# Kernel optimization log

Hardware: AMD Instinct MI355X
Metric: run time of the kernel (lower is better)

## Reference

```python
"""Hybrid diffusion / flow-matching backbone over latent tokens with a context prefix.

Inputs:
  x      (BATCH, SEQ, D_MODEL)      noisy latent tokens, flattened grid (row = t // GRID_W, col = t % GRID_W)
  c      (BATCH, D_MODEL)           conditioning vector (timestep + pooled condition)
  ctx    (BATCH, CTX_LEN, D_MODEL)  context tokens (un-noised prefix of the same trunk)
  c_ctx  (D_MODEL,)                 learned constant modulation vector for context tokens
  plus per-layer weights.
Output:
  (BATCH, SEQ, D_MODEL) latent stream after DEPTH layers and a final RMSNorm.

Layer i uses token mixer (i mod 3): 0 = gated GQA with QK-RMSNorm and 2-D axial rotary,
1 = gated 2-D neighbourhood attention with relative position bias, 2 = gated multi-head
latent attention with a decoupled 2-D rotary key. Each layer is one adaLN-modulated,
pre-RMSNorm, gated-residual sub-layer; the mixer branch carries a SiLU gate path.
"""
import jax, jax.numpy as jnp
from jax import lax

D_MODEL = 1024
BATCH = 4
SEQ = 8192
DEPTH = 4

GRID_W = 64
CTX_LEN = 256
N_MIXERS = 3
Q_BLOCK = 128
ROPE_THETA = 10000.0
NORM_EPS = 1e-6

GQA_HEAD_DIM = 128
GQA_HEADS = D_MODEL // GQA_HEAD_DIM
GQA_KV_HEADS = GQA_HEADS // 4
GQA_GROUP = GQA_HEADS // GQA_KV_HEADS
GQA_WIDTH = GQA_HEADS * GQA_HEAD_DIM
GQA_KV_WIDTH = GQA_KV_HEADS * GQA_HEAD_DIM
GQA_PROJ = 2 * GQA_WIDTH + 2 * GQA_KV_WIDTH

NA_HEAD_DIM = 64
NA_HEADS = D_MODEL // NA_HEAD_DIM
NA_WIDTH = NA_HEADS * NA_HEAD_DIM
NA_KH = 8
NA_KW = 16
NA_PROJ = 4 * NA_WIDTH

MLA_HEADS = 8
MLA_Q_LORA = 512
MLA_KV_LORA = 256
MLA_NOPE = 128
MLA_ROPE = 64
MLA_V = 128
MLA_WIDTH = MLA_HEADS * MLA_V
MLA_PROJ = MLA_Q_LORA + MLA_KV_LORA + MLA_ROPE + MLA_WIDTH


def rms_norm(x, g):
    xf = x.astype(jnp.float32)
    y = xf * lax.rsqrt(jnp.mean(xf * xf, axis=-1, keepdims=True) + NORM_EPS)
    return (y * g.astype(jnp.float32)).astype(x.dtype)


def axial_rope_tables(n_tok, rot_dim):
    n_freq = rot_dim // 4
    inv = ROPE_THETA ** (-jnp.arange(n_freq, dtype=jnp.float32) / n_freq)
    t = jnp.arange(n_tok)
    row = (t // GRID_W).astype(jnp.float32)
    col = (t % GRID_W).astype(jnp.float32)
    ang_r = row[:, None] * inv
    ang_c = col[:, None] * inv
    ang = jnp.concatenate([ang_r, ang_r, ang_c, ang_c], axis=-1)
    return jnp.cos(ang), jnp.sin(ang)


def apply_axial_rope(x, cos, sin):
    n_freq = x.shape[-1] // 4
    bshape = (cos.shape[0],) + (1,) * (x.ndim - 3) + (cos.shape[1],)
    xs = x.reshape(x.shape[:-1] + (2, 2, n_freq))
    rot = jnp.concatenate([-xs[..., 1:2, :], xs[..., 0:1, :]], axis=-2).reshape(x.shape)
    return x * cos.reshape(bshape).astype(x.dtype) + rot * sin.reshape(bshape).astype(x.dtype)


def blocked_attention(q, k, v, scale):
    b, n_q = q.shape[:2]
    nb = n_q // Q_BLOCK
    qb = jnp.moveaxis(q.reshape((b, nb, Q_BLOCK) + q.shape[2:]), 1, 0)

    def one_block(q_blk):
        s = jnp.einsum('bqkgd,bnkd->bkgqn', q_blk, k, preferred_element_type=jnp.float32) * scale
        p = jax.nn.softmax(s, axis=-1).astype(v.dtype)
        return jnp.einsum('bkgqn,bnkd->bqkgd', p, v)

    o = lax.map(one_block, qb)
    return jnp.moveaxis(o, 0, 1).reshape((b, n_q) + o.shape[3:])


def gqa_axial_mixer(h_lat, h_ctx, w_in, q_g, k_g, w_out, cos, sin, need_ctx):
    def project(h):
        b, n = h.shape[:2]
        q, k, v, g = jnp.split(h @ w_in, [GQA_WIDTH, GQA_WIDTH + GQA_KV_WIDTH, GQA_WIDTH + 2 * GQA_KV_WIDTH], axis=-1)
        q = rms_norm(q.reshape(b, n, GQA_KV_HEADS, GQA_GROUP, GQA_HEAD_DIM), q_g)
        k = rms_norm(k.reshape(b, n, GQA_KV_HEADS, GQA_HEAD_DIM), k_g)
        v = v.reshape(b, n, GQA_KV_HEADS, GQA_HEAD_DIM)
        return q, k, v, g

    q_l, k_l, v_l, g_l = project(h_lat)
    q_c, k_c, v_c, g_c = project(h_ctx)
    q_l = apply_axial_rope(q_l, cos, sin)
    k_l = apply_axial_rope(k_l, cos, sin)
    scale = GQA_HEAD_DIM ** -0.5
    o_l = blocked_attention(q_l, jnp.concatenate([k_c, k_l], axis=1), jnp.concatenate([v_c, v_l], axis=1), scale)
    y_l = (o_l.reshape(h_lat.shape[:2] + (GQA_WIDTH,)) * jax.nn.silu(g_l)) @ w_out
    if not need_ctx:
        return y_l, None
    o_c = blocked_attention(q_c, k_c, v_c, scale)
    y_c = (o_c.reshape(h_ctx.shape[:2] + (GQA_WIDTH,)) * jax.nn.silu(g_c)) @ w_out
    return y_l, y_c


def neighbourhood_mixer(h_lat, h_ctx, w_in, rpb, w_out, need_ctx):
    b, n = h_lat.shape[:2]
    rows = n // GRID_W
    kh = min(NA_KH, rows)
    kw = NA_KW

    def project(h):
        q, k, v, g = jnp.split(h @ w_in, [NA_WIDTH, 2 * NA_WIDTH, 3 * NA_WIDTH], axis=-1)
        sh = h.shape[:2] + (NA_HEADS, NA_HEAD_DIM)
        return q.reshape(sh), k.reshape(sh), v.reshape(sh), g

    q_l, k_l, v_l, g_l = project(h_lat)
    q_c, k_c, v_c, g_c = project(h_ctx)
    grid = (b, rows, GRID_W, NA_HEADS, NA_HEAD_DIM)
    qg, kg, vg = q_l.reshape(grid), k_l.reshape(grid), v_l.reshape(grid)
    scale = NA_HEAD_DIM ** -0.5
    row_start = jnp.clip(jnp.arange(rows) - kh // 2, 0, rows - kh)
    col_idx = jnp.clip(jnp.arange(GRID_W) - kw // 2, 0, GRID_W - kw)[:, None] + jnp.arange(kw)
    col_off = col_idx - jnp.arange(GRID_W)[:, None] + (NA_KW - 1)

    def row_block(r):
        rs = row_start[r]
        q_r = lax.dynamic_index_in_dim(qg, r, axis=1, keepdims=False)
        k_win = lax.dynamic_slice_in_dim(kg, rs, kh, axis=1)[:, :, col_idx]
        v_win = lax.dynamic_slice_in_dim(vg, rs, kh, axis=1)[:, :, col_idx]
        row_off = rs + jnp.arange(kh) - r + (NA_KH - 1)
        bias = rpb[:, row_off[None, :, None], col_off[:, None, :]]
        s_loc = jnp.einsum('bqhd,biqjhd->bhqij', q_r, k_win, preferred_element_type=jnp.float32) * scale + bias
        s_ctx = jnp.einsum('bqhd,bchd->bhqc', q_r, k_c, preferred_element_type=jnp.float32) * scale
        s = jnp.concatenate([s_loc.reshape(b, NA_HEADS, GRID_W, kh * kw), s_ctx], axis=-1)
        p = jax.nn.softmax(s, axis=-1).astype(v_l.dtype)
        p_loc = p[..., :kh * kw].reshape(b, NA_HEADS, GRID_W, kh, kw)
        p_ctx = p[..., kh * kw:]
        return jnp.einsum('bhqij,biqjhd->bqhd', p_loc, v_win) + jnp.einsum('bhqc,bchd->bqhd', p_ctx, v_c)

    o = lax.map(row_block, jnp.arange(rows))
    o = jnp.moveaxis(o, 0, 1).reshape(b, n, NA_WIDTH)
    y_l = (o * jax.nn.silu(g_l)) @ w_out
    if not need_ctx:
        return y_l, None
    o_c = blocked_attention(q_c[:, :, :, None, :], k_c, v_c, scale)
    y_c = (o_c.reshape(h_ctx.shape[:2] + (NA_WIDTH,)) * jax.nn.silu(g_c)) @ w_out
    return y_l, y_c


def mla_mixer(h_lat, h_ctx, w_in, q_g, kv_g, w_uq, w_ukv, w_out, cos, sin, need_ctx):
    def project(h, use_rope):
        b, n = h.shape[:2]
        c_q, c_kv, k_r, g = jnp.split(h @ w_in, [MLA_Q_LORA, MLA_Q_LORA + MLA_KV_LORA, MLA_Q_LORA + MLA_KV_LORA + MLA_ROPE], axis=-1)
        q = (rms_norm(c_q, q_g) @ w_uq).reshape(b, n, MLA_HEADS, MLA_NOPE + MLA_ROPE)
        kv = (rms_norm(c_kv, kv_g) @ w_ukv).reshape(b, n, MLA_HEADS, MLA_NOPE + MLA_V)
        q_nope, q_rope = q[..., :MLA_NOPE], q[..., MLA_NOPE:]
        k_nope, v = kv[..., :MLA_NOPE], kv[..., MLA_NOPE:]
        k_r = k_r[:, :, None, :]
        if use_rope:
            q_rope = apply_axial_rope(q_rope, cos, sin)
            k_r = apply_axial_rope(k_r, cos, sin)
        q = jnp.concatenate([q_nope, q_rope], axis=-1)
        k = jnp.concatenate([k_nope, jnp.broadcast_to(k_r, (b, n, MLA_HEADS, MLA_ROPE))], axis=-1)
        return q, k, v, g

    q_l, k_l, v_l, g_l = project(h_lat, True)
    q_c, k_c, v_c, g_c = project(h_ctx, False)
    scale = (MLA_NOPE + MLA_ROPE) ** -0.5
    o_l = blocked_attention(q_l[:, :, :, None, :], jnp.concatenate([k_c, k_l], axis=1), jnp.concatenate([v_c, v_l], axis=1), scale)
    y_l = (o_l.reshape(h_lat.shape[:2] + (MLA_WIDTH,)) * jax.nn.silu(g_l)) @ w_out
    if not need_ctx:
        return y_l, None
    o_c = blocked_attention(q_c[:, :, :, None, :], k_c, v_c, scale)
    y_c = (o_c.reshape(h_ctx.shape[:2] + (MLA_WIDTH,)) * jax.nn.silu(g_c)) @ w_out
    return y_l, y_c


def setup_inputs(seed: int = 0) -> dict:
    key = jax.random.key(seed)
    ks = jax.random.split(key, 24)
    f32 = jnp.float32
    D = D_MODEL
    n_a = len(range(0, DEPTH, N_MIXERS))
    n_b = len(range(1, DEPTH, N_MIXERS))
    n_c = len(range(2, DEPTH, N_MIXERS))

    def dense(k, shape):
        return jax.random.normal(k, shape, f32) * shape[-2] ** -0.5

    def gain(k, shape):
        return 1.0 + 0.05 * jax.random.normal(k, shape, f32)

    return {
        'x': jax.random.normal(ks[0], (BATCH, SEQ, D), f32),
        'c': jax.random.normal(ks[1], (BATCH, D), f32),
        'ctx': jax.random.normal(ks[2], (BATCH, CTX_LEN, D), f32),
        'c_ctx': jax.random.normal(ks[3], (D,), f32),
        'mod_w': 0.5 * dense(ks[4], (DEPTH, D, 3 * D)),
        'mod_b': 0.01 * jax.random.normal(ks[5], (DEPTH, 3 * D), f32),
        'norm_g': gain(ks[6], (DEPTH, D)),
        'final_g': gain(ks[7], (D,)),
        'ga_w_in': dense(ks[8], (n_a, D, GQA_PROJ)),
        'ga_q_g': gain(ks[9], (n_a, GQA_HEAD_DIM)),
        'ga_k_g': gain(ks[10], (n_a, GQA_HEAD_DIM)),
        'ga_w_out': dense(ks[11], (n_a, GQA_WIDTH, D)),
        'na_w_in': dense(ks[12], (n_b, D, NA_PROJ)),
        'na_rpb': 0.1 * jax.random.normal(ks[13], (n_b, NA_HEADS, 2 * NA_KH - 1, 2 * NA_KW - 1), f32),
        'na_w_out': dense(ks[14], (n_b, NA_WIDTH, D)),
        'mla_w_in': dense(ks[15], (n_c, D, MLA_PROJ)),
        'mla_q_g': gain(ks[16], (n_c, MLA_Q_LORA)),
        'mla_kv_g': gain(ks[17], (n_c, MLA_KV_LORA)),
        'mla_w_uq': dense(ks[18], (n_c, MLA_Q_LORA, MLA_HEADS * (MLA_NOPE + MLA_ROPE))),
        'mla_w_ukv': dense(ks[19], (n_c, MLA_KV_LORA, MLA_HEADS * (MLA_NOPE + MLA_V))),
        'mla_w_out': dense(ks[20], (n_c, MLA_WIDTH, D)),
    }


def reference(x, c, ctx, c_ctx, mod_w, mod_b, norm_g, final_g,
              ga_w_in, ga_q_g, ga_k_g, ga_w_out,
              na_w_in, na_rpb, na_w_out,
              mla_w_in, mla_q_g, mla_kv_g, mla_w_uq, mla_w_ukv, mla_w_out):
    n_lat = x.shape[1]
    cos_a, sin_a = axial_rope_tables(n_lat, GQA_HEAD_DIM)
    cos_m, sin_m = axial_rope_tables(n_lat, MLA_ROPE)
    xc = ctx
    for i in range(DEPTH):
        kind, j = i % N_MIXERS, i // N_MIXERS
        need_ctx = i < DEPTH - 1
        shift, scale, gate = jnp.split(jax.nn.silu(c) @ mod_w[i] + mod_b[i], 3, axis=-1)
        shift_c, scale_c, gate_c = jnp.split(jax.nn.silu(c_ctx) @ mod_w[i] + mod_b[i], 3, axis=-1)
        h = rms_norm(x, norm_g[i]) * (1.0 + scale[:, None]) + shift[:, None]
        hc = rms_norm(xc, norm_g[i]) * (1.0 + scale_c) + shift_c
        if kind == 0:
            y, yc = gqa_axial_mixer(h, hc, ga_w_in[j], ga_q_g[j], ga_k_g[j], ga_w_out[j], cos_a, sin_a, need_ctx)
        elif kind == 1:
            y, yc = neighbourhood_mixer(h, hc, na_w_in[j], na_rpb[j], na_w_out[j], need_ctx)
        else:
            y, yc = mla_mixer(h, hc, mla_w_in[j], mla_q_g[j], mla_kv_g[j], mla_w_uq[j], mla_w_ukv[j], mla_w_out[j], cos_m, sin_m, need_ctx)
        x = x + gate[:, None] * y
        if need_ctx:
            xc = xc + gate_c * yc
    return rms_norm(x, final_g)
```

## Files before the change

### kernel.hip

```cpp
#include <hip/hip_runtime.h>
#include <hip/hip_cooperative_groups.h>
#include <cstdio>
#include <cstring>
namespace cg = cooperative_groups;

#define LAS __attribute__((address_space(3)))
typedef unsigned short bf16_t;
typedef short bf16x8 __attribute__((ext_vector_type(8)));
typedef short s16x4 __attribute__((ext_vector_type(4)));
typedef float f32x4 __attribute__((ext_vector_type(4)));
typedef float f32x16 __attribute__((ext_vector_type(16)));
typedef unsigned u32x4 __attribute__((ext_vector_type(4)));
typedef unsigned u32x2 __attribute__((ext_vector_type(2)));

constexpr int NB = 4, SEQ = 8192, CTX = 256, DM = 1024, TPB = SEQ + CTX, T = NB * TPB;
constexpr int DEPTH = 4;
constexpr float EPS = 1e-6f;
constexpr int NTHREADS = 512;
constexpr int LDS_BYTES = 131072;

constexpr size_t OFF_XSC = 0;
constexpr size_t OFF_HB = OFF_XSC + (size_t)NB * CTX * DM * 4;
constexpr size_t OFF_PJ = OFF_HB + (size_t)T * DM * 2;
constexpr size_t OFF_QM = OFF_PJ + (size_t)T * 4096 * 2;
constexpr size_t OFF_W = OFF_QM + (size_t)T * 1536 * 2;
constexpr size_t W_GA_IN = 0, W_GA_OUT = W_GA_IN + 2ull * 2560 * 1024, W_NA_IN = W_GA_OUT + 2ull * 1024 * 1024, W_NA_OUT = W_NA_IN + 4096ull * 1024,
                 W_ML_IN = W_NA_OUT + 1024ull * 1024, W_ML_UQ = W_ML_IN + 2048ull * 1024, W_ML_UKV = W_ML_UQ + 1536ull * 512, W_ML_OUT = W_ML_UKV + 2048ull * 256,
                 W_END = W_ML_OUT + 1024ull * 1024;
constexpr size_t OFF_MODP = OFF_W + W_END * 2;
constexpr size_t OFF_MOD = OFF_MODP + 16ull * 4 * 5 * 3072 * 4;
constexpr size_t OFF_TABA = OFF_MOD + 4ull * 5 * 3072 * 4;
constexpr size_t OFF_TABM = OFF_TABA + 128ull * 32 * 8;
constexpr size_t OFF_BAR = OFF_TABM + 128ull * 16 * 8;
constexpr size_t WS_END = OFF_BAR + 3456ull * 4;

struct Op { int type, i0, i1, i2; unsigned long long a, b, o; };
enum { OP_PRE = 0, OP_MODFIN, OP_NORM, OP_GEMM_BF, OP_GEMM_RES, OP_GQA_POST, OP_ATT_GQA, OP_ATT_NA, OP_MLA_POST1, OP_MLA_POST2, OP_ATT_MLA, OP_FINAL, OP_GEMM_BF_NOSYNC };
enum { IN_X = 0, IN_C, IN_CTX, IN_CCTX, IN_MODW, IN_MODB, IN_NORMG, IN_FINALG, IN_GA_WIN, IN_GA_QG, IN_GA_KG, IN_GA_WOUT, IN_NA_WIN, IN_NA_RPB, IN_NA_WOUT,
       IN_ML_WIN, IN_ML_QG, IN_ML_KVG, IN_ML_WUQ, IN_ML_WUKV, IN_ML_WOUT, N_IN };
struct Params { const float* in[N_IN]; float* out; char* ws; };
#define KAS __attribute__((address_space(4)))
typedef const KAS Params* KP;

#ifndef PROBE_DUP
#define PROBE_DUP 0
#endif
constexpr int MAXOPS = 64;
struct Prog { Op ops[MAXOPS]; int n; };
constexpr void prog_add1(Prog& P, int type, int i0, int i1, int i2, size_t a, size_t b, size_t o) { Op& q = P.ops[P.n++]; q.type = type; q.i0 = i0; q.i1 = i1; q.i2 = i2; q.a = a; q.b = b; q.o = o; }
constexpr void prog_add(Prog& P, int type, int i0, int i1, int i2, size_t a, size_t b, size_t o) {
  const bool gemm = type == OP_GEMM_BF || type == OP_GEMM_BF_NOSYNC;
  if ((PROBE_DUP & 1) && gemm) prog_add1(P, OP_GEMM_BF, i0, i1, i2, a, b, o);
  if ((PROBE_DUP & 2) && type == OP_ATT_GQA) prog_add1(P, type, i0, 1, i2, a, b, o);
  if ((PROBE_DUP & 4) && type == OP_ATT_MLA) prog_add1(P, type, i0, 1, i2, a, b, o);
  if ((PROBE_DUP & 8) && type == OP_ATT_NA) prog_add1(P, type, i0, 1, i2, a, b, o);
  if ((PROBE_DUP & 16) && type == OP_NORM) prog_add1(P, type, i0, i1, i2, a, b, o);
  prog_add1(P, type, i0, i1, i2, a, b, o);
}
constexpr Prog make_prog() {
  Prog P{}; P.n = 0;
  const size_t W = OFF_W, hb = OFF_HB, pj = OFF_PJ, qm = OFF_QM;
  prog_add(P, OP_PRE, 0, 0, 0, 0, 0, 0);
  prog_add(P, OP_MODFIN, 0, 0, 0, 0, 0, 0);
  for (int i = 0; i < DEPTH; ++i) {
    const int kind = i % 3, j = i / 3, need_ctx = i < DEPTH - 1;
    prog_add(P, OP_NORM, i, 0, 0, 0, 0, 0);
    if (kind == 0) {
      prog_add(P, OP_GEMM_BF, 2560, 1024, 1024, hb, W + 2 * (W_GA_IN + (size_t)j * 2560 * 1024), pj);
      prog_add(P, OP_GQA_POST, j, 0, 0, 0, 0, 0);
      prog_add(P, OP_ATT_GQA, need_ctx, 0, 0, 0, 0, 0);
      prog_add(P, OP_GEMM_RES, i, 0, 2560, pj + 2 * 1536, W + 2 * (W_GA_OUT + (size_t)j * 1024 * 1024), 0);
    } else if (kind == 1) {
      prog_add(P, OP_GEMM_BF, 4096, 1024, 1024, hb, W + 2 * W_NA_IN, pj);
      prog_add(P, OP_ATT_NA, need_ctx, 0, 0, 0, 0, 0);
      prog_add(P, OP_GEMM_RES, i, 0, 4096, pj + 2 * 3072, W + 2 * W_NA_OUT, 0);
    } else {
      prog_add(P, OP_GEMM_BF, 2048, 1024, 1024, hb, W + 2 * W_ML_IN, pj);
      prog_add(P, OP_MLA_POST1, 0, 0, 0, 0, 0, 0);
      prog_add(P, OP_GEMM_BF_NOSYNC, 1536, 512, 2048, pj, W + 2 * W_ML_UQ, qm);
      prog_add(P, OP_GEMM_BF, 2048, 256, 2048, pj + 2 * 512, W + 2 * W_ML_UKV, pj + (size_t)T * 2048 * 2);
      prog_add(P, OP_MLA_POST2, 0, 0, 0, 0, 0, 0);
      prog_add(P, OP_ATT_MLA, need_ctx, 0, 0, 0, 0, 0);
      prog_add(P, OP_GEMM_RES, i, 0, 2048, pj + 2 * 832, W + 2 * W_ML_OUT, 0);
    }
  }
  prog_add(P, OP_FINAL, 0, 0, 0, 0, 0, 0);
  return P;
}
__device__ const Prog PROG = make_prog();

struct WDesc { int in_idx; int K, N, Npad, tile0; unsigned src_off, dst_off; int pad_; };
constexpr int NWD = 10;
struct WTab { WDesc d[NWD]; int ntiles; };
constexpr WTab make_wtab() {
  WTab t{}; int nt = 0, wi = 0;
  auto addw = [&](int in_idx, size_t src_off, size_t dst, int K, int N, int Npad) { WDesc& w = t.d[wi++]; w.in_idx = in_idx; w.src_off = (unsigned)src_off; w.dst_off = (unsigned)dst; w.K = K; w.N = N; w.Npad = Npad; w.tile0 = nt; w.pad_ = 0; nt += (K / 64) * (Npad / 64); };
  addw(IN_GA_WIN, 0, W_GA_IN, 1024, 2560, 2560); addw(IN_GA_WIN, 1024ull * 2560, W_GA_IN + 2560ull * 1024, 1024, 2560, 2560);
  addw(IN_GA_WOUT, 0, W_GA_OUT, 1024, 1024, 1024); addw(IN_GA_WOUT, 1024ull * 1024, W_GA_OUT + 1024ull * 1024, 1024, 1024, 1024);
  addw(IN_NA_WIN, 0, W_NA_IN, 1024, 4096, 4096); addw(IN_NA_WOUT, 0, W_NA_OUT, 1024, 1024, 1024);
  addw(IN_ML_WIN, 0, W_ML_IN, 1024, 1856, 2048); addw(IN_ML_WUQ, 0, W_ML_UQ, 512, 1536, 1536); addw(IN_ML_WUKV, 0, W_ML_UKV, 256, 2048, 2048); addw(IN_ML_WOUT, 0, W_ML_OUT, 1024, 1024, 1024);
  t.ntiles = nt; return t;
}
__device__ const WTab WTAB = make_wtab();

__device__ const float INV_A[32] = {1.000000000e+00f, 7.498942614e-01f, 5.623413324e-01f, 4.216965139e-01f, 3.162277639e-01f, 2.371373773e-01f, 1.778279394e-01f, 1.333521307e-01f, 1.000000015e-01f, 7.498941571e-02f, 5.623413250e-02f, 4.216965288e-02f, 3.162277490e-02f, 2.371373773e-02f, 1.778279431e-02f, 1.333521493e-02f, 9.999999776e-03f, 7.498941850e-03f, 5.623413250e-03f, 4.216964822e-03f, 3.162277630e-03f, 2.371373586e-03f, 1.778279431e-03f, 1.333521446e-03f, 1.000000047e-03f, 7.498942432e-04f, 5.623413017e-04f, 4.216965172e-04f, 3.162277571e-04f, 2.371373703e-04f, 1.778279402e-04f, 1.333521504e-04f};
__device__ const float INV_M[16] = {1.000000000e+00f, 5.623413324e-01f, 3.162277639e-01f, 1.778279394e-01f, 1.000000015e-01f, 5.623413250e-02f, 3.162277490e-02f, 1.778279431e-02f, 9.999999776e-03f, 5.623413250e-03f, 3.162277630e-03f, 1.778279431e-03f, 1.000000047e-03f, 5.623413017e-04f, 3.162277571e-04f, 1.778279402e-04f};

__device__ __forceinline__ float bf2f(short b) { return __uint_as_float(((unsigned)(unsigned short)b) << 16); }
__device__ __forceinline__ unsigned cvtpk(float lo, float hi) { unsigned r; asm volatile("v_cvt_pk_bf16_f32 %0, %1, %2" : "=v"(r) : "v"(lo), "v"(hi)); return r; }
__device__ __forceinline__ bf16x8 pack8(const float* v) { u32x4 w = {cvtpk(v[0], v[1]), cvtpk(v[2], v[3]), cvtpk(v[4], v[5]), cvtpk(v[6], v[7])}; return *reinterpret_cast<bf16x8*>(&w); }
__device__ __forceinline__ float silu_f(float g) { return g * __builtin_amdgcn_rcpf(1.f + __builtin_amdgcn_exp2f(-g * 1.4426950408889634f)); }
__device__ __forceinline__ float wave_sum(float v) {
#pragma unroll
  for (int o = 32; o >= 1; o >>= 1) v += __shfl_xor(v, o);
  return v;
}
__device__ __forceinline__ const float* res_src(KP p, int layer, int row) {
  const int b = row / TPB, j = row - b * TPB;
  if (j < CTX) return (layer == 0 ? p->in[IN_CTX] : (const float*)(p->ws + OFF_XSC)) + ((size_t)b * CTX + j) * DM;
  return (layer == 0 ? p->in[IN_X] : (const float*)p->out) + ((size_t)b * SEQ + (j - CTX)) * DM;
}

namespace pg8 {
constexpr int BM = 256, BK = 64, HALF = 128, HTB = HALF * BK * 2, STAGE_BYTES = 8 * HTB, NXCD = 8, WGM = 8;
__device__ __forceinline__ int lds_byte(int r, int c) { const int st = (r >> 4) * 2 + (c >> 5), rr = r & 15, cc = c & 31, ob = rr * 64 + cc * 2; return st * 1024 + (ob ^ (((ob >> 9) & 1) << 5)); }
__device__ __forceinline__ void stage_rc(int b, int& R, int& C) { const int st = b / 1024, sb = b % 1024, swz = sb ^ (((sb >> 9) & 1) << 5); R = (st >> 1) * 16 + swz / 64; C = (st & 1) * 32 + (swz % 64) / 2; }
__device__ __forceinline__ int perm32(int rho) { const int n = rho >> 4, i = rho & 15; return 8 * (i >> 2) + 4 * n + (i & 3); }
struct Unit { int pm, pn; };
struct Gemm { const bf16_t* A; const bf16_t* Bt; int M, N, K, lda; };
struct StaticOrder {
  int nM, nN, nwg, G, c;
  __device__ void init(int M, int N, int G_, int c_) { nM = M / BM; nN = N / BM; nwg = nM * nN; G = G_; c = c_; }
  __device__ bool next(int i, Unit& u) const {
    const long L = (long)i * G + c; if (L >= nwg) return false;
    int wgid = (int)L; { const int q = nwg / NXCD, r = nwg % NXCD, xcd = wgid % NXCD, off = wgid / NXCD; wgid = (xcd < r ? xcd * (q + 1) : r * (q + 1) + (xcd - r) * q) + off; }
    const int nig = WGM * nN, gid = wgid / nig, fm = gid * WGM, gsz = (nM - fm) < WGM ? (nM - fm) : WGM;
    u.pm = fm + ((wgid % nig) % gsz); u.pn = (wgid % nig) / gsz; return true;
  }
};
struct EpiBf16 {
  static constexpr bool PERM = true;
  bf16_t* O; int ldc;
  __device__ __forceinline__ void operator()(const f32x4 (&acc)[2][2][4][2], const Unit& u, int wr, int wc, int fr, int fq) const {
    const int row0 = u.pm * BM + wr * 64 + fr, col0 = u.pn * BM + wc * 32 + 8 * fq;
#pragma unroll
    for (int ai = 0; ai < 2; ++ai)
#pragma unroll
      for (int m = 0; m < 4; ++m) { bf16_t* rowp = O + (size_t)(row0 + ai * HALF + m * 16) * ldc + col0;
#pragma unroll
        for (int bj = 0; bj < 2; ++bj) { const f32x4 v0 = acc[ai][bj][m][0], v1 = acc[ai][bj][m][1];
          u32x4 w; w.x = cvtpk(v0[0], v0[1]); w.y = cvtpk(v0[2], v0[3]); w.z = cvtpk(v1[0], v1[1]); w.w = cvtpk(v1[2], v1[3]);
          *(u32x4*)(rowp + bj * HALF) = w; } }
  }
};
struct EpiResid {
  static constexpr bool PERM = false;
  const float* res_lat; const float* res_ctx; float* out_lat; float* out_ctx; const float* mod;
  __device__ __forceinline__ void operator()(const f32x4 (&acc)[2][2][4][2], const Unit& u, int wr, int wc, int fr, int fq) const {
    const int b = u.pm / 33, lt = u.pm - b * 33;
    const float* rb; float* ob; const float* g;
    if (lt == 0) { rb = res_ctx + (size_t)b * CTX * DM; ob = out_ctx + (size_t)b * CTX * DM; g = mod + 4 * 3072 + 2048; }
    else { const size_t o = ((size_t)b * SEQ + (size_t)(lt - 1) * 256) * DM; rb = res_lat + o; ob = out_lat + o; g = mod + b * 3072 + 2048; }
    const int lr0 = wr * 64 + fr, col0 = u.pn * BM + wc * 32 + 4 * fq;
    f32x4 gv[2][2];
#pragma unroll
    for (int bj = 0; bj < 2; ++bj)
#pragma unroll
      for (int n = 0; n < 2; ++n) gv[bj][n] = *(const f32x4*)(g + col0 + bj * HALF + n * 16);
#pragma unroll
    for (int ai = 0; ai < 2; ++ai)
#pragma unroll
      for (int m = 0; m < 4; ++m) { const size_t ro = (size_t)(lr0 + ai * HALF + m * 16) * DM + col0;
#pragma unroll
        for (int bj = 0; bj < 2; ++bj)
#pragma unroll
          for (int n = 0; n < 2; ++n) { const f32x4 r = *(const f32x4*)(rb + ro + bj * HALF + n * 16);
            *(f32x4*)(ob + ro + bj * HALF + n * 16) = r + gv[bj][n] * acc[ai][bj][m][n]; } }
  }
};

template <class Epi>
__device__ __forceinline__ void gemm_phase(LAS unsigned char* lds, const Gemm g, const StaticOrder& S, const Epi& E, const int tid) {
  const int wid = __builtin_amdgcn_readfirstlane(tid >> 6), lane = tid & 63, wr = wid >> 2, wc = wid & 3, fr = lane & 15, fq = lane >> 4;
  const int K = g.K, nt = K / BK, lda = g.lda;
  unsigned voffA[2], voffB[2];
#pragma unroll
  for (int i = 0; i < 2; ++i) { int R, C; stage_rc(tid * 16 + i * 8192, R, C); const int Rb = Epi::PERM ? ((R & ~31) + perm32(R & 31)) : R;
    voffA[i] = (unsigned)(R * lda + C) * 2u; voffB[i] = (unsigned)(Rb * K + C) * 2u; }
  const size_t kstep = (size_t)(BK * 2);
  const size_t hstepA = (size_t)HALF * lda * 2, hstepB = (size_t)HALF * K * 2;
  const size_t tstepA = 2 * hstepA, tstepB = 2 * hstepB;
  const unsigned ldsw = (unsigned)wid * 1024u;
  const int aoff = lds_byte(wr * 64 + fr, fq * 8), boff = lds_byte(wc * 32 + fr, fq * 8);
#define PG8_SA(b, h) (((b) * 2 + (h)) * HTB)
#define PG8_SB(b, h) ((4 + (b) * 2 + (h)) * HTB)
#define PG8_STAGE(bufoff, gbase, voff) do { _Pragma("unroll") for (int _i = 0; _i < 2; ++_i) \
    __builtin_amdgcn_global_load_lds((const unsigned*)((const char*)(gbase) + (voff)[_i]), (LAS unsigned*)(lds + (bufoff) + ldsw + _i * 8192), 16, 0, 0); } while (0)
#define PG8_LDA(dst, b, h) do { _Pragma("unroll") for (int m = 0; m < 4; ++m) _Pragma("unroll") for (int k = 0; k < 2; ++k) dst[m][k] = *(const LAS bf16x8*)(lds + PG8_SA(b, h) + aoff + m * 2048 + k * 1024); } while (0)
#define PG8_LDB(dst, b, h) do { _Pragma("unroll") for (int n = 0; n < 2; ++n) _Pragma("unroll") for (int k = 0; k < 2; ++k) dst[n][k] = *(const LAS bf16x8*)(lds + PG8_SB(b, h) + boff + n * 2048 + k * 1024); } while (0)
#define PG8_MMA(ai, bj, At, Bt) do { __builtin_amdgcn_s_setprio(1); _Pragma("unroll") for (int m = 0; m < 4; ++m) _Pragma("unroll") for (int n = 0; n < 2; ++n) _Pragma("unroll") for (int k = 0; k < 2; ++k) \
    acc[ai][bj][m][n] = __builtin_amdgcn_mfma_f32_16x16x32_bf16(Bt[n][k], At[m][k], acc[ai][bj][m][n], 0, 0, 0); __builtin_amdgcn_s_setprio(0); } while (0)
#define PG8_WAIT_V(n) asm volatile("s_waitcnt vmcnt(" #n ")" ::: "memory")
#define PG8_WAIT_L(n) asm volatile("s_waitcnt lgkmcnt(" #n ")" ::: "memory")
#define PG8_BAR __builtin_amdgcn_s_barrier()
#define PG8_SCHED __builtin_amdgcn_sched_barrier(0)
  Unit cur, nxt; int ui = 0;
  if (!S.next(0, cur)) return;
  f32x4 acc[2][2][4][2];
#pragma unroll
  for (int a = 0; a < 2; ++a)
#pragma unroll
    for (int b = 0; b < 2; ++b)
#pragma unroll
      for (int m = 0; m < 4; ++m)
#pragma unroll
        for (int n = 0; n < 2; ++n) acc[a][b][m][n] = (f32x4){0.f, 0.f, 0.f, 0.f};
  bf16x8 At[4][2], B0[2][2], B1[2][2];
  const char* cA = (const char*)g.A + (size_t)cur.pm * tstepA; const char* cB = (const char*)g.Bt + (size_t)cur.pn * tstepB;
  PG8_STAGE(PG8_SB(0, 0), cB, voffB); PG8_STAGE(PG8_SA(0, 0), cA, voffA); PG8_STAGE(PG8_SB(0, 1), cB + hstepB, voffB); PG8_STAGE(PG8_SA(0, 1), cA + hstepA, voffA);
  if (wr == 1) PG8_BAR;
  PG8_WAIT_V(4); PG8_BAR;
  PG8_STAGE(PG8_SB(1, 0), cB + kstep, voffB); PG8_STAGE(PG8_SA(1, 0), cA + kstep, voffA); PG8_STAGE(PG8_SB(1, 1), cB + hstepB + kstep, voffB);
  PG8_WAIT_V(6); PG8_BAR;
  for (;;) {
    const bool has_next = S.next(ui + 1, nxt);
    const char* nA = has_next ? (const char*)g.A + (size_t)nxt.pm * tstepA : cA; const char* nB = has_next ? (const char*)g.Bt + (size_t)nxt.pn * tstepB : cB;
    for (int t = 0; t < nt; t += 2) {
      const bool last = (t == nt - 2);
      const char* a1 = cA + (size_t)(t + 1) * kstep;
      const char* a2 = last ? nA : cA + (size_t)(t + 2) * kstep; const char* b2 = last ? nB : cB + (size_t)(t + 2) * kstep;
      const char* a3 = a2 + kstep; const char* b3 = b2 + kstep;
      PG8_LDB(B0, 0, 0); PG8_SCHED; PG8_LDA(At, 0, 0); PG8_STAGE(PG8_SA(1, 1), a1 + hstepA, voffA);
      PG8_WAIT_L(8); PG8_BAR; PG8_WAIT_L(0); PG8_MMA(0, 0, At, B0); PG8_BAR; PG8_SCHED;
      PG8_LDB(B1, 0, 1); PG8_STAGE(PG8_SB(0, 0), b2, voffB);
      PG8_BAR; PG8_WAIT_L(0); PG8_MMA(0, 1, At, B1); PG8_BAR;
      PG8_LDA(At, 0, 1); PG8_STAGE(PG8_SA(0, 0), a2, voffA);
      PG8_BAR; PG8_WAIT_L(0); PG8_MMA(1, 0, At, B0); PG8_BAR; PG8_SCHED;
      PG8_STAGE(PG8_SB(0, 1), b2 + hstepB, voffB);
      PG8_WAIT_V(6); PG8_BAR; PG8_MMA(1, 1, At, B1); PG8_BAR;
      PG8_LDB(B0, 1, 0); PG8_SCHED; PG8_LDA(At, 1, 0); PG8_STAGE(PG8_SA(0, 1), a2 + hstepA, voffA);
      PG8_WAIT_L(8); PG8_BAR; PG8_WAIT_L(0); PG8_MMA(0, 0, At, B0); PG8_BAR; PG8_SCHED;
      PG8_LDB(B1, 1, 1); PG8_STAGE(PG8_SB(1, 0), b3, voffB);
      PG8_BAR; PG8_WAIT_L(0); PG8_MMA(0, 1, At, B1); PG8_BAR;
      PG8_LDA(At, 1, 1); PG8_STAGE(PG8_SA(1, 0), a3, voffA);
      PG8_BAR; PG8_WAIT_L(0); PG8_MMA(1, 0, At, B0); PG8_BAR; PG8_SCHED;
      PG8_STAGE(PG8_SB(1, 1), b3 + hstepB, voffB);
      PG8_WAIT_V(6); PG8_BAR; PG8_MMA(1, 1, At, B1); PG8_BAR;
    }
    E(acc, cur, wr, wc, fr, fq);
    if (!has_next) break;
#pragma unroll
    for (int a = 0; a < 2; ++a)
#pragma unroll
      for (int b = 0; b < 2; ++b)
#pragma unroll
        for (int m = 0; m < 4; ++m)
#pragma unroll
          for (int n = 0; n < 2; ++n) acc[a][b][m][n] = (f32x4){0.f, 0.f, 0.f, 0.f};
    cur = nxt; cA = nA; cB = nB; ++ui;
  }
  PG8_WAIT_V(0);
  if (wr == 0) PG8_BAR;
  PG8_BAR;
#undef PG8_SA
#undef PG8_SB
#undef PG8_STAGE
#undef PG8_LDA
#undef PG8_LDB
#undef PG8_MMA
#undef PG8_WAIT_V
#undef PG8_WAIT_L
#undef PG8_BAR
#undef PG8_SCHED
}
}

#define SBAR() __builtin_amdgcn_sched_barrier(0)
__device__ __forceinline__ int crow(int r, int hi) { return (r & 3) + 8 * (r >> 2) + 4 * hi; }
constexpr float THR = 8.f;
template <int DQK> struct ScaleOf;
template <> struct ScaleOf<64> { static constexpr float v = 0.125f; };
template <> struct ScaleOf<128> { static constexpr float v = 0.088388347648318440f; };
template <> struct ScaleOf<192> { static constexpr float v = 0.072168783648703220f; };

template <int DQK>
__device__ __forceinline__ void partialSM(f32x16& p0, f32x16& p1, float& m_reg, float& mn, float& alpha) {
  constexpr float SCALE = ScaleOf<DQK>::v, C = SCALE * 1.4426950408889634f;
  float pmax = p0[0];
#pragma unroll
  for (int r = 1; r < 16; ++r) pmax = fmaxf(pmax, p0[r]);
#pragma unroll
  for (int r = 0; r < 16; ++r) pmax = fmaxf(pmax, p1[r]);
  { auto rr = __builtin_amdgcn_permlane32_swap(__float_as_uint(pmax), __float_as_uint(pmax), false, false);
    pmax = fmaxf(__uint_as_float(rr[0]), __uint_as_float(rr[1])); }
  if (__builtin_expect(__all(pmax - m_reg <= THR / SCALE), 1)) { mn = m_reg; alpha = 1.f; }
  else { mn = fmaxf(m_reg, pmax); alpha = __builtin_amdgcn_exp2f((m_reg - mn) * C); m_reg = mn; }
  const float mnC = -mn * C;
#pragma unroll
  for (int r = 0; r < 16; ++r) p0[r] = fmaf(p0[r], C, mnC);
#pragma unroll
  for (int r = 0; r < 16; ++r) p1[r] = fmaf(p1[r], C, mnC);
#pragma unroll
  for (int r = 0; r < 16; ++r) p0[r] = __builtin_amdgcn_exp2f(p0[r]);
}
__device__ __forceinline__ void finishSM(f32x16& p0, f32x16& p1, float alpha, float& l_reg, bf16x8& pa0, bf16x8& pa1, bf16x8& pa2, bf16x8& pa3) {
#pragma unroll
  for (int r = 0; r < 16; ++r) p1[r] = __builtin_amdgcn_exp2f(p1[r]);
  float ps = 0;
#pragma unroll
  for (int r = 0; r < 16; ++r) ps += p0[r];
#pragma unroll
  for (int r = 0; r < 16; ++r) ps += p1[r];
  { auto rr = __builtin_amdgcn_permlane32_swap(__float_as_uint(ps), __float_as_uint(ps), false, false);
    ps = __uint_as_float(rr[0]) + __uint_as_float(rr[1]); }
  l_reg = l_reg * alpha + ps;
#define PK4(P, BASE, OUT) do { unsigned a0 = cvtpk(P[BASE + 0], P[BASE + 1]), a1 = cvtpk(P[BASE + 2], P[BASE + 3]);   \
    unsigned b0 = cvtpk(P[BASE + 4], P[BASE + 5]), b1 = cvtpk(P[BASE + 6], P[BASE + 7]);                              \
    auto r0 = __builtin_amdgcn_permlane32_swap(a0, b0, false, false); auto r1 = __builtin_amdgcn_permlane32_swap(a1, b1, false, false); \
    u32x4 w = {r0[0], r1[0], r0[1], r1[1]}; OUT = *reinterpret_cast<bf16x8*>(&w); } while (0)
  PK4(p0, 0, pa0); PK4(p0, 8, pa1); PK4(p1, 0, pa2); PK4(p1, 8, pa3);
#undef PK4
}
template <int DQK>
__device__ __forceinline__ void qkt(f32x16& p0, f32x16& p1, const char* Ks, const bf16x8* qr, int r32, int hi) {
  constexpr int RB = DQK * 2;
  p0 = f32x16{}; p1 = f32x16{};
#pragma unroll
  for (int d0 = 0; d0 < DQK / 16; ++d0) { const int cb = (d0 * 16 + hi * 8) * 2;
    bf16x8 b0 = *reinterpret_cast<const bf16x8*>(Ks + r32 * RB + (cb ^ ((r32 & 7) << 4)));
    bf16x8 b1 = *reinterpret_cast<const bf16x8*>(Ks + (32 + r32) * RB + (cb ^ ((r32 & 7) << 4)));
    p0 = __builtin_amdgcn_mfma_f32_32x32x16_bf16(b0, qr[d0], p0, 0, 0, 0);
    p1 = __builtin_amdgcn_mfma_f32_32x32x16_bf16(b1, qr[d0], p1, 0, 0, 0); }
}
template <int NCB> __device__ __forceinline__ int v_st(int k, int c) { const int kk = (k & ~0xC) | ((k & 4) << 1) | ((k & 8) >> 1); return ((kk >> 3) * NCB + (c >> 5)) * 512 + ((kk & 7) * 32 + (c & 31)) * 2; }
__device__ __forceinline__ int v_rd_base(int lane) { return ((lane & 3) << 3) | (((lane >> 2) & 3) << 6) | (((lane >> 4) & 1) << 5) | (((lane >> 5) & 1) << 8); }
template <int OFF> __device__ __forceinline__ s16x4 tr_read(int vb) {
  s16x4 r; asm volatile("ds_read_b64_tr_b16 %0, %1 offset:%2" : "=&v"(r) : "v"(vb), "i"(OFF) : "memory"); return r;
}
template <int NCB, int D0> __device__ __forceinline__ void pv_one(f32x16& od, int vb, bf16x8 pa0, bf16x8 pa1, bf16x8 pa2, bf16x8 pa3) {
#define VOFF(ks, half) (D0 * 512 + (ks) * (NCB * 1024) + (half) * (NCB * 512))
  const s16x4 l0 = tr_read<VOFF(0, 0)>(vb), h0 = tr_read<VOFF(0, 1)>(vb), l1 = tr_read<VOFF(1, 0)>(vb), h1 = tr_read<VOFF(1, 1)>(vb);
  const s16x4 l2 = tr_read<VOFF(2, 0)>(vb), h2 = tr_read<VOFF(2, 1)>(vb), l3 = tr_read<VOFF(3, 0)>(vb), h3 = tr_read<VOFF(3, 1)>(vb);
#undef VOFF
  asm volatile("s_waitcnt lgkmcnt(0)" ::: "memory"); SBAR();
#define PK(L, H) (bf16x8){L[0], L[1], L[2], L[3], H[0], H[1], H[2], H[3]}
  od = __builtin_amdgcn_mfma_f32_32x32x16_bf16(pa0, PK(l0, h0), od, 0, 0, 0);
  od = __builtin_amdgcn_mfma_f32_32x32x16_bf16(pa1, PK(l1, h1), od, 0, 0, 0);
  od = __builtin_amdgcn_mfma_f32_32x32x16_bf16(pa2, PK(l2, h2), od, 0, 0, 0);
  od = __builtin_amdgcn_mfma_f32_32x32x16_bf16(pa3, PK(l3, h3), od, 0, 0, 0);
#undef PK
}
template <int NCB> __device__ __forceinline__ void pv_all(f32x16* o, int vb, bf16x8 pa0, bf16x8 pa1, bf16x8 pa2, bf16x8 pa3) {
  pv_one<NCB, 0>(o[0], vb, pa0, pa1, pa2, pa3); pv_one<NCB, 1>(o[1], vb, pa0, pa1, pa2, pa3);
  if constexpr (NCB == 4) { pv_one<NCB, 2>(o[2], vb, pa0, pa1, pa2, pa3); pv_one<NCB, 3>(o[3], vb, pa0, pa1, pa2, pa3); }
}

template <int DQK, int DV, int MODE, int SD>
__device__ __forceinline__ void attn_body(const bf16_t* __restrict__ Qb, int ldq, const bf16_t* __restrict__ Kp, const bf16_t* __restrict__ K2p, const bf16_t* __restrict__ Vp, int ldk,
                                          int krow_base, bf16_t* __restrict__ OG, int ldo, int NT, int na_r0, char* lds, int tid, int dummy) {
  constexpr int NQ = DQK / 16, NCB = DV / 32, SHM_K = 64 * DQK * 2, SHM_V = 64 * DV * 2, RB = DQK * 2;
  constexpr int NKC = DQK / 64, NVC = DV / 64;
  constexpr float SCALE = ScaleOf<DQK>::v;
  const int wid = tid >> 6, lane = tid & 63, r32 = lane & 31, hi = lane >> 5;
  constexpr int SE = 0, SO = SD - 1;
  char* V_lds = lds; char* K_lds = lds + 2 * SHM_V;
  float* wsl = (float*)(lds + 2 * SHM_V + 2 * SHM_K) + wid * 64; float* li_l = wsl; float* al_l = wsl + 32;
  const float* bias_l = (const float*)(lds + 2 * SHM_V + 2 * SHM_K + 8 * 64 * 4);
  float m_reg = -1e30f, l_reg = 0; f32x16 o[NCB]; bf16x8 qr[NQ];
#pragma unroll
  for (int d = 0; d < NCB; ++d) o[d] = f32x16{};
  const bf16_t* Qw = Qb + (size_t)(wid * 32 + r32) * ldq + hi * 8;
#pragma unroll
  for (int d0 = 0; d0 < NQ; ++d0) qr[d0] = *reinterpret_cast<const bf16x8*>(Qw + d0 * 16);
  const int sr = tid >> 4, sc = (tid & 15) * 8, sr8 = tid >> 3, sc8 = (tid & 7) * 8;
  const int vb0 = (int)(uintptr_t)V_lds + v_rd_base(lane);
  struct { bf16x8 k[NKC], v[NVC]; } sr_[SD];
  auto tile_row = [&](int j) -> int {
    if constexpr (MODE == 0) return krow_base + j * 64;
    else { if (j < 4) return krow_base + j * 64; int kr = na_r0 - 8 + j; kr = kr < 0 ? 0 : (kr > 127 ? 127 : kr); return krow_base + CTX + kr * 64; }
  };
#define SLOAD(i, j) do { const size_t kr_ = (size_t)tile_row(j);                                                                              \
    if constexpr (DQK >= 128) { sr_[i].k[0] = *reinterpret_cast<const bf16x8*>(Kp + (kr_ + sr) * ldk + sc); sr_[i].k[1] = *reinterpret_cast<const bf16x8*>(Kp + (kr_ + 32 + sr) * ldk + sc); } \
    if constexpr (DQK == 192) sr_[i].k[2] = *reinterpret_cast<const bf16x8*>(K2p + (kr_ + sr8) * ldk + sc8);                                 \
    if constexpr (DQK == 64) sr_[i].k[0] = *reinterpret_cast<const bf16x8*>(Kp + (kr_ + sr8) * ldk + sc8);                                   \
    if constexpr (DV == 128) { sr_[i].v[0] = *reinterpret_cast<const bf16x8*>(Vp + (kr_ + sr) * ldk + sc); sr_[i].v[1] = *reinterpret_cast<const bf16x8*>(Vp + (kr_ + 32 + sr) * ldk + sc); } \
    else sr_[i].v[0] = *reinterpret_cast<const bf16x8*>(Vp + (kr_ + sr8) * ldk + sc8); } while (0)
#define KSW(row, colB) ((row) * RB + ((colB) ^ (((row) & 7) << 4)))
#define SWRITE(b, i) do {                                                                                                                       \
    if constexpr (DV == 128) { *(bf16x8*)(V_lds + (b) * SHM_V + v_st<NCB>(sr, sc)) = sr_[i].v[0]; *(bf16x8*)(V_lds + (b) * SHM_V + v_st<NCB>(32 + sr, sc)) = sr_[i].v[1]; } \
    else *(bf16x8*)(V_lds + (b) * SHM_V + v_st<NCB>(sr8, sc8)) = sr_[i].v[0];                                                                  \
    if constexpr (DQK >= 128) { *(bf16x8*)(K_lds + (b) * SHM_K + KSW(sr, sc * 2)) = sr_[i].k[0]; *(bf16x8*)(K_lds + (b) * SHM_K + KSW(32 + sr, sc * 2)) = sr_[i].k[1]; } \
    if constexpr (DQK == 192) *(bf16x8*)(K_lds + (b) * SHM_K + KSW(sr8, 256 + sc8 * 2)) = sr_[i].k[2];                                        \
    if constexpr (DQK == 64) *(bf16x8*)(K_lds + (b) * SHM_K + KSW(sr8, sc8 * 2)) = sr_[i].k[0]; } while (0)
#define SWAIT() asm volatile("s_waitcnt vmcnt(%0)" :: "n"(SD == 2 ? NKC + NVC : 0) : "memory")
#define RESC(a) do { if (__any((a) < 1.f)) { if (hi == 0) al_l[r32] = (a); asm volatile("s_waitcnt lgkmcnt(0)" ::: "memory"); \
    _Pragma("unroll") for (int d = 0; d < NCB; ++d) _Pragma("unroll") for (int r = 0; r < 16; ++r) o[d][r] *= al_l[crow(r, hi)]; } } while (0)
  auto na_mask = [&](f32x16& p0, f32x16& p1, int j) {
    if constexpr (MODE == 1) {
      if (j >= 4) {
        const int krraw = na_r0 - 8 + j, r = na_r0 + (wid >> 1);
        int rs = r - 4; rs = rs < 0 ? 0 : (rs > 120 ? 120 : rs);
        const float NINF = -__builtin_inff();
        if (krraw < rs || krraw >= rs + 8) {
#pragma unroll
          for (int q = 0; q < 16; ++q) { p0[q] = NINF; p1[q] = NINF; }
        } else {
          const float* brow = bias_l + (krraw - r + 7) * 32;
          const int c = (wid & 1) * 32 + r32; int cs = c - 8; cs = cs < 0 ? 0 : (cs > 48 ? 48 : cs);
#pragma unroll
          for (int q = 0; q < 16; ++q) {
            const int k0 = crow(q, hi), k1 = 32 + k0;
            int i0 = k0 - c + 15, i1 = k1 - c + 15; i0 = i0 < 0 ? 0 : (i0 > 30 ? 30 : i0); i1 = i1 < 0 ? 0 : (i1 > 30 ? 30 : i1);
            const float b0 = brow[i0], b1 = brow[i1];
            p0[q] = (k0 >= cs && k0 < cs + 16) ? p0[q] + b0 : NINF;
            p1[q] = (k1 >= cs && k1 < cs + 16) ? p1[q] + b1 : NINF;
          }
        }
      }
    }
  };
  f32x16 pA0, pA1, pB0, pB1; float mnA, mnB, alA, alB; bf16x8 pa0, pa1, pa2, pa3;
  SLOAD(SE, 0); asm volatile("s_waitcnt vmcnt(0)" ::: "memory"); SWRITE(0, SE); __syncthreads();
  qkt<DQK>(pA0, pA1, K_lds, qr, r32, hi); na_mask(pA0, pA1, 0); partialSM<DQK>(pA0, pA1, m_reg, mnA, alA);
  SLOAD(SO, 1); if constexpr (SD == 2) { if (2 < NT) SLOAD(SE, 2); }
  SWAIT(); SWRITE(1, SO); __syncthreads();
  for (int j = 1; j + 1 < NT; j += 2) {
    SBAR(); qkt<DQK>(pB0, pB1, K_lds + SHM_K, qr, r32, hi);
    finishSM(pA0, pA1, alA, l_reg, pa0, pa1, pa2, pa3); SBAR();
    SLOAD(SO, j + SD); SBAR();
    pv_all<NCB>(o, vb0, pa0, pa1, pa2, pa3); na_mask(pB0, pB1, j); partialSM<DQK>(pB0, pB1, m_reg, mnB, alB);
    __syncthreads(); SWAIT(); SWRITE(0, SE);
    RESC(alB); __syncthreads();
    SBAR(); qkt<DQK>(pA0, pA1, K_lds, qr, r32, hi);
    finishSM(pB0, pB1, alB, l_reg, pa0, pa1, pa2, pa3); SBAR();
    if (SD == 1 || j + 3 < NT) SLOAD(SE, j + 1 + SD); SBAR();
    pv_all<NCB>(o, vb0 + SHM_V, pa0, pa1, pa2, pa3); na_mask(pA0, pA1, j + 1); partialSM<DQK>(pA0, pA1, m_reg, mnA, alA);
    __syncthreads(); SWAIT(); SWRITE(1, SO);
    RESC(alA); __syncthreads();
  }
  SBAR(); qkt<DQK>(pB0, pB1, K_lds + SHM_K, qr, r32, hi);
  finishSM(pA0, pA1, alA, l_reg, pa0, pa1, pa2, pa3); SBAR();
  pv_all<NCB>(o, vb0, pa0, pa1, pa2, pa3); na_mask(pB0, pB1, NT - 1); partialSM<DQK>(pB0, pB1, m_reg, mnB, alB);
  __syncthreads(); RESC(alB);
  finishSM(pB0, pB1, alB, l_reg, pa0, pa1, pa2, pa3); SBAR();
  pv_all<NCB>(o, vb0 + SHM_V, pa0, pa1, pa2, pa3);
  if (dummy) { if (l_reg == 123.456f) OG[tid] = (bf16_t)(cvtpk(o[0][0], o[1][3]) & 0xffffu); return; }
  if (hi == 0) li_l[r32] = l_reg; asm volatile("s_waitcnt lgkmcnt(0)" ::: "memory");
  float rli[16];
#pragma unroll
  for (int r = 0; r < 16; ++r) rli[r] = __builtin_amdgcn_rcpf(li_l[crow(r, hi)]);
  bf16_t* Ow = OG + (size_t)(wid * 32) * ldo;
#pragma unroll
  for (int r = 0; r < 16; ++r) { const int orow = crow(r, hi);
#pragma unroll
    for (int d0 = 0; d0 < NCB; ++d0) { bf16_t* pp = Ow + (size_t)orow * ldo + d0 * 32 + r32;
      const float g = bf2f((short)*pp); const float v = o[d0][r] * rli[r] * silu_f(g);
      *pp = (bf16_t)(cvtpk(v, v) & 0xffffu); } }
#undef SLOAD
#undef SWRITE
#undef SWAIT
#undef RESC
#undef KSW
}

template <int DQK, int DV>
__device__ __forceinline__ void attn_body_seq(const bf16_t* __restrict__ Qb, int ldq, const bf16_t* __restrict__ Kp, const bf16_t* __restrict__ K2p, const bf16_t* __restrict__ Vp, int ldk,
                                              int krow_base, bf16_t* __restrict__ OG, int ldo, int NT, char* lds, int tid, int dummy) {
  constexpr int NQ = DQK / 16, NCB = DV / 32, SHM_K = 64 * DQK * 2, SHM_V = 64 * DV * 2, RB = DQK * 2;
  constexpr int NKC = DQK / 64, NVC = DV / 64;
  const int wid = tid >> 6, lane = tid & 63, r32 = lane & 31, hi = lane >> 5;
  char* V_lds = lds; char* K_lds = lds + 2 * SHM_V;
  float* wsl = (float*)(lds + 2 * SHM_V + 2 * SHM_K) + wid * 64; float* li_l = wsl; float* al_l = wsl + 32;
  float m_reg = -1e30f, l_reg = 0; f32x16 o[NCB]; bf16x8 qr[NQ];
#pragma unroll
  for (int d = 0; d < NCB; ++d) o[d] = f32x16{};
  const bf16_t* Qw = Qb + (size_t)(wid * 32 + r32) * ldq + hi * 8;
#pragma unroll
  for (int d0 = 0; d0 < NQ; ++d0) qr[d0] = *reinterpret_cast<const bf16x8*>(Qw + d0 * 16);
  const int sr = tid >> 4, sc = (tid & 15) * 8, sr8 = tid >> 3, sc8 = (tid & 7) * 8;
  const int vb0 = (int)(uintptr_t)V_lds + v_rd_base(lane);
  bf16x8 sk[NKC], sv[NVC];
#define SLOAD(j) do { const size_t kr_ = (size_t)(krow_base + (j) * 64);                                                                      \
    if constexpr (DQK >= 128) { sk[0] = *reinterpret_cast<const bf16x8*>(Kp + (kr_ + sr) * ldk + sc); sk[1] = *reinterpret_cast<const bf16x8*>(Kp + (kr_ + 32 + sr) * ldk + sc); } \
    if constexpr (DQK == 192) sk[2] = *reinterpret_cast<const bf16x8*>(K2p + (kr_ + sr8) * ldk + sc8);                                       \
    if constexpr (DQK == 64) sk[0] = *reinterpret_cast<const bf16x8*>(Kp + (kr_ + sr8) * ldk + sc8);                                         \
    if constexpr (DV == 128) { sv[0] = *reinterpret_cast<const bf16x8*>(Vp + (kr_ + sr) * ldk + sc); sv[1] = *reinterpret_cast<const bf16x8*>(Vp + (kr_ + 32 + sr) * ldk + sc); } \
    else sv[0] = *reinterpret_cast<const bf16x8*>(Vp + (kr_ + sr8) * ldk + sc8); } while (0)
#define KSW(row, colB) ((row) * RB + ((colB) ^ (((row) & 7) << 4)))
#define SWRITE(b) do {                                                                                                                          \
    if constexpr (DV == 128) { *(bf16x8*)(V_lds + (b) * SHM_V + v_st<NCB>(sr, sc)) = sv[0]; *(bf16x8*)(V_lds + (b) * SHM_V + v_st<NCB>(32 + sr, sc)) = sv[1]; } \
    else *(bf16x8*)(V_lds + (b) * SHM_V + v_st<NCB>(sr8, sc8)) = sv[0];                                                                        \
    if constexpr (DQK >= 128) { *(bf16x8*)(K_lds + (b) * SHM_K + KSW(sr, sc * 2)) = sk[0]; *(bf16x8*)(K_lds + (b) * SHM_K + KSW(32 + sr, sc * 2)) = sk[1]; } \
    if constexpr (DQK == 192) *(bf16x8*)(K_lds + (b) * SHM_K + KSW(sr8, 256 + sc8 * 2)) = sk[2];                                              \
    if constexpr (DQK == 64) *(bf16x8*)(K_lds + (b) * SHM_K + KSW(sr8, sc8 * 2)) = sk[0]; } while (0)
  SLOAD(0); asm volatile("s_waitcnt vmcnt(0)" ::: "memory"); SWRITE(0); __syncthreads();
  for (int j = 0; j < NT; ++j) {
    const int bsel = j & 1;
    if (j + 1 < NT) SLOAD(j + 1);
    SBAR();
    f32x16 p0, p1; float mn, al; bf16x8 pa0, pa1, pa2, pa3;
    qkt<DQK>(p0, p1, K_lds + bsel * SHM_K, qr, r32, hi);
    partialSM<DQK>(p0, p1, m_reg, mn, al);
    finishSM(p0, p1, al, l_reg, pa0, pa1, pa2, pa3);
    if (__any(al < 1.f)) { if (hi == 0) al_l[r32] = al; asm volatile("s_waitcnt lgkmcnt(0)" ::: "memory");
#pragma unroll
      for (int d = 0; d < NCB; ++d)
#pragma unroll
        for (int r = 0; r < 16; ++r) o[d][r] *= al_l[crow(r, hi)]; }
    SBAR();
    pv_all<NCB>(o, vb0 + bsel * SHM_V, pa0, pa1, pa2, pa3);
    if (j + 1 < NT) SWRITE(bsel ^ 1);
    __syncthreads();
  }
  if (dummy) { if (l_reg == 123.456f) OG[tid] = (bf16_t)(cvtpk(o[0][0], o[1][3]) & 0xffffu); return; }
  if (hi == 0) li_l[r32] = l_reg; asm volatile("s_waitcnt lgkmcnt(0)" ::: "memory");
  float rli[16];
#pragma unroll
  for (int r = 0; r < 16; ++r) rli[r] = __builtin_amdgcn_rcpf(li_l[crow(r, hi)]);
  bf16_t* Ow = OG + (size_t)(wid * 32) * ldo;
#pragma unroll
  for (int r = 0; r < 16; ++r) { const int orow = crow(r, hi);
#pragma unroll
    for (int d0 = 0; d0 < NCB; ++d0) { bf16_t* pp = Ow + (size_t)orow * ldo + d0 * 32 + r32;
      const float g = bf2f((short)*pp); const float v = o[d0][r] * rli[r] * silu_f(g);
      *pp = (bf16_t)(cvtpk(v, v) & 0xffffu); } }
#undef SLOAD
#undef SWRITE
#undef KSW
}

__device__ __forceinline__ void phase_pre(KP p, char* lds, const int tid) {
  float* tl = (float*)lds;
  for (int tt = blockIdx.x; tt < WTAB.ntiles; tt += gridDim.x) {
    int di = 0;
    for (int i = 1; i < NWD; ++i) if (tt >= WTAB.d[i].tile0) di = i;
    const WDesc wd = WTAB.d[di];
    const float* src = p->in[wd.in_idx] + wd.src_off; bf16_t* dst = (bf16_t*)(p->ws + OFF_W) + wd.dst_off; const int K = wd.K, N = wd.N, local = tt - wd.tile0;
    const int nkt = K >> 6, kt = local % nkt, ntile = local / nkt;
    const int kk = tid >> 3, n8 = (tid & 7) * 8;
    f32x4 a = {0.f, 0.f, 0.f, 0.f}, b = a;
    if (ntile * 64 < N) { const float* sp = src + (size_t)(kt * 64 + kk) * N + ntile * 64 + n8; a = *(const f32x4*)sp; b = *(const f32x4*)(sp + 4); }
    __syncthreads();
#pragma unroll
    for (int i = 0; i < 4; ++i) { tl[(n8 + i) * 65 + kk] = a[i]; tl[(n8 + 4 + i) * 65 + kk] = b[i]; }
    __syncthreads();
    const int n = tid >> 3, k8 = (tid & 7) * 8; float v[8];
#pragma unroll
    for (int i = 0; i < 8; ++i) v[i] = tl[n * 65 + k8 + i];
    *(bf16x8*)(dst + (size_t)(ntile * 64 + n) * K + kt * 64 + k8) = pack8(v);
  }
  float* part = (float*)(p->ws + OFF_MODP);
  for (int it = blockIdx.x; it < 4 * 16 * 6; it += gridDim.x) {
    const int nb = it % 6, kc = (it / 6) & 15, layer = it / 96;
    __syncthreads();
    if (tid < 320) { const int s = tid >> 6, kk = tid & 63; const float cv = s < 4 ? p->in[IN_C][s * DM + kc * 64 + kk] : p->in[IN_CCTX][kc * 64 + kk]; tl[tid] = silu_f(cv); }
    __syncthreads();
    const int n = nb * 512 + tid; const float* wp = p->in[IN_MODW] + ((size_t)layer * DM + kc * 64) * 3072 + n;
    float a0 = 0, a1 = 0, a2 = 0, a3 = 0, a4 = 0;
#pragma unroll 8
    for (int kk = 0; kk < 64; ++kk) { const float w = wp[(size_t)kk * 3072]; a0 += tl[kk] * w; a1 += tl[64 + kk] * w; a2 += tl[128 + kk] * w; a3 += tl[192 + kk] * w; a4 += tl[256 + kk] * w; }
    float* pp = part + ((size_t)(kc * 4 + layer) * 5) * 3072 + n;
    pp[0] = a0; pp[3072] = a1; pp[2 * 3072] = a2; pp[3 * 3072] = a3; pp[4 * 3072] = a4;
  }
  for (int i = blockIdx.x * NTHREADS + tid; i < 128 * 48; i += gridDim.x * NTHREADS) {
    int pos, f; float inv; float2* dstp;
    if (i < 128 * 32) { pos = i >> 5; f = i & 31; inv = INV_A[f]; dstp = (float2*)(p->ws + OFF_TABA) + i; }
    else { const int q = i - 128 * 32; pos = q >> 4; f = q & 15; inv = INV_M[f]; dstp = (float2*)(p->ws + OFF_TABM) + q; }
    const float angf = (float)pos * inv;
    const double ang = (double)angf, k = __builtin_rint(ang * 0.15915494309189535), r = ang - k * 6.283185307179586476925287, r2 = r * r;
    double sn = r, cs = 1.0, ts = r, tc = 1.0;
#pragma unroll 1
    for (int q = 1; q <= 14; ++q) { tc = -tc * r2 / (double)((2 * q - 1) * (2 * q)); cs += tc; ts = -ts * r2 / (double)((2 * q) * (2 * q + 1)); sn += ts; }
    *dstp = make_float2((float)cs, (float)sn);
  }
}
__device__ __forceinline__ void phase_modfin(KP p, const int tid) {
  const float* part = (const float*)(p->ws + OFF_MODP); float* mod = (float*)(p->ws + OFF_MOD);
  for (int i = blockIdx.x * NTHREADS + tid; i < 4 * 5 * 3072; i += gridDim.x * NTHREADS) {
    const int n = i % 3072, layer = i / (5 * 3072);
    float a = p->in[IN_MODB][layer * 3072 + n];
#pragma unroll
    for (int kc = 0; kc < 16; ++kc) a += part[(size_t)kc * (4 * 5 * 3072) + i];
    mod[i] = a;
  }
}
__device__ __forceinline__ void phase_norm(KP p, int layer, const int tid) {
  const int lane = tid & 63, gw = blockIdx.x * 8 + (tid >> 6), nw = gridDim.x * 8;
  const float* mod = (const float*)(p->ws + OFF_MOD) + (size_t)layer * 5 * 3072; const float* g = p->in[IN_NORMG] + layer * DM; bf16_t* hb = (bf16_t*)(p->ws + OFF_HB);
  for (int row = gw; row < T; row += nw) {
    const float* xr = res_src(p, layer, row);
    const int b = row / TPB, j = row - b * TPB; const float* m = mod + (j < CTX ? 4 : b) * 3072;
    f32x4 v[4]; float ss = 0;
#pragma unroll
    for (int i = 0; i < 4; ++i) { v[i] = *(const f32x4*)(xr + i * 256 + lane * 4); ss += v[i][0] * v[i][0] + v[i][1] * v[i][1] + v[i][2] * v[i][2] + v[i][3] * v[i][3]; }
    ss = wave_sum(ss); const float rstd = rsqrtf(ss * (1.f / DM) + EPS);
#pragma unroll
    for (int i = 0; i < 4; ++i) { const int col = i * 256 + lane * 4; const f32x4 gg = *(const f32x4*)(g + col), sh = *(const f32x4*)(m + col), scl = *(const f32x4*)(m + 1024 + col);
      float y[4];
#pragma unroll
      for (int e = 0; e < 4; ++e) y[e] = v[i][e] * rstd * gg[e] * (1.f + scl[e]) + sh[e];
      u32x2 w = {cvtpk(y[0], y[1]), cvtpk(y[2], y[3])}; *(u32x2*)(hb + (size_t)row * DM + col) = w; }
  }
}
__device__ __forceinline__ void phase_final(KP p, const int tid) {
  const int lane = tid & 63, gw = blockIdx.x * 8 + (tid >> 6), nw = gridDim.x * 8;
  for (int row = gw; row < NB * SEQ; row += nw) {
    float* xr = p->out + (size_t)row * DM; f32x4 v[4]; float ss = 0;
#pragma unroll
    for (int i = 0; i < 4; ++i) { v[i] = *(const f32x4*)(xr + i * 256 + lane * 4); ss += v[i][0] * v[i][0] + v[i][1] * v[i][1] + v[i][2] * v[i][2] + v[i][3] * v[i][3]; }
    ss = wave_sum(ss); const float rstd = rsqrtf(ss * (1.f / DM) + EPS);
#pragma unroll
    for (int i = 0; i < 4; ++i) { const int col = i * 256 + lane * 4; const f32x4 gg = *(const f32x4*)(p->in[IN_FINALG] + col); *(f32x4*)(xr + col) = v[i] * rstd * gg; }
  }
}
__device__ __forceinline__ void phase_gqa_post(KP p, int j, const int tid) {
  const int lane = tid & 63, gw = blockIdx.x * 8 + (tid >> 6), nw = gridDim.x * 8, g4 = lane >> 4, i = lane & 15;
  bf16_t* pj = (bf16_t*)(p->ws + OFF_PJ); const float2* tab = (const float2*)(p->ws + OFF_TABA);
  const float* qg = p->in[IN_GA_QG] + j * 128; const float* kg = p->in[IN_GA_KG] + j * 128;
  for (int wi = gw; wi < T * 10 / 4; wi += nw) {
    const int hv = wi * 4 + g4, row = hv / 10, h = hv - row * 10;
    bf16_t* ptr = pj + (size_t)row * 2560 + h * 128 + i * 8;
    const bf16x8 raw = *(const bf16x8*)ptr; float x[8]; float ss = 0;
#pragma unroll
    for (int e = 0; e < 8; ++e) { x[e] = bf2f(raw[e]); ss += x[e] * x[e]; }
    ss += __shfl_xor(ss, 1); ss += __shfl_xor(ss, 2); ss += __shfl_xor(ss, 4); ss += __shfl_xor(ss, 8);
    const float rstd = rsqrtf(ss * (1.f / 128.f) + EPS); const float* gn = (h < 8 ? qg : kg) + i * 8;
#pragma unroll
    for (int e = 0; e < 8; ++e) x[e] = x[e] * rstd * gn[e];
    const int b = row / TPB, jj = row - b * TPB; const bool lat = jj >= CTX; const int t = jj - CTX;
    const int axis = i >> 3, half = (i >> 2) & 1, pos = lat ? (axis ? (t & 63) : (t >> 6)) : 0;
    float y[8];
#pragma unroll
    for (int e = 0; e < 8; ++e) { const float xp = __shfl_xor(x[e], 4); const float2 cs = tab[pos * 32 + (i & 3) * 8 + e];
      y[e] = lat ? (half ? x[e] * cs.x + xp * cs.y : x[e] * cs.x - xp * cs.y) : x[e]; }
    *(bf16x8*)ptr = pack8(y);
  }
}
__device__ __forceinline__ void phase_mla_post1(KP p, const int tid) {
  const int lane = tid & 63, gw = blockIdx.x * 8 + (tid >> 6), nw = gridDim.x * 8;
  bf16_t* pj = (bf16_t*)(p->ws + OFF_PJ); const float2* tab = (const float2*)(p->ws + OFF_TABM); const float* qgp = p->in[IN_ML_QG]; const float* kvgp = p->in[IN_ML_KVG];
  for (int row = gw; row < T; row += nw) {
    bf16_t* pr = pj + (size_t)row * 2048;
    { const bf16x8 raw = *(const bf16x8*)(pr + lane * 8); float x[8]; float ss = 0;
#pragma unroll
      for (int e = 0; e < 8; ++e) { x[e] = bf2f(raw[e]); ss += x[e] * x[e]; }
      ss = wave_sum(ss); const float rstd = rsqrtf(ss * (1.f / 512.f) + EPS);
#pragma unroll
      for (int e = 0; e < 8; ++e) x[e] = x[e] * rstd * qgp[lane * 8 + e];
      *(bf16x8*)(pr + lane * 8) = pack8(x); }
    { const int l2 = lane & 31; const bf16x8 raw = *(const bf16x8*)(pr + 512 + l2 * 8); float x[8]; float ss = 0;
#pragma unroll
      for (int e = 0; e < 8; ++e) { x[e] = bf2f(raw[e]); ss += x[e] * x[e]; }
      ss = wave_sum(ss) * 0.5f; const float rstd = rsqrtf(ss * (1.f / 256.f) + EPS);
#pragma unroll
      for (int e = 0; e < 8; ++e) x[e] = x[e] * rstd * kvgp[l2 * 8 + e];
      if (lane < 32) *(bf16x8*)(pr + 512 + l2 * 8) = pack8(x); }
    { const int b = row / TPB, jj = row - b * TPB; const bool lat = jj >= CTX; const int t = jj - CTX;
      const int l3 = lane & 7; const bf16x8 raw = *(const bf16x8*)(pr + 768 + l3 * 8);
      const int axis = l3 >> 2, half = (l3 >> 1) & 1, pos = lat ? (axis ? (t & 63) : (t >> 6)) : 0; float y[8];
#pragma unroll
      for (int e = 0; e < 8; ++e) { const float x = bf2f(raw[e]); const float xp = __shfl_xor(x, 2); const float2 cs = tab[pos * 16 + (l3 & 1) * 8 + e];
        y[e] = half ? x * cs.x + xp * cs.y : x * cs.x - xp * cs.y; }
      if (lat && lane < 8) *(bf16x8*)(pr + 768 + l3 * 8) = pack8(y); }
  }
}
__device__ __forceinline__ void phase_mla_post2(KP p, const int tid) {
  const int lane = tid & 63, gw = blockIdx.x * 8 + (tid >> 6), nw = gridDim.x * 8, h = lane >> 3, i = lane & 7;
  bf16_t* qm = (bf16_t*)(p->ws + OFF_QM); const float2* tab = (const float2*)(p->ws + OFF_TABM);
  for (int lr = gw; lr < NB * SEQ; lr += nw) {
    const int b = lr >> 13, t = lr & 8191; const size_t row = (size_t)b * TPB + CTX + t;
    bf16_t* ptr = qm + row * 1536 + h * 192 + 128 + i * 8; const bf16x8 raw = *(const bf16x8*)ptr;
    const int axis = i >> 2, half = (i >> 1) & 1, pos = axis ? (t & 63) : (t >> 6); float y[8];
#pragma unroll
    for (int e = 0; e < 8; ++e) { const float x = bf2f(raw[e]); const float xp = __shfl_xor(x, 2); const float2 cs = tab[pos * 16 + (i & 1) * 8 + e];
      y[e] = half ? x * cs.x + xp * cs.y : x * cs.x - xp * cs.y; }
    *(bf16x8*)ptr = pack8(y);
  }
}
__device__ __forceinline__ void phase_att_gqa(KP p, int need_ctx, int dummy, char* lds, const int tid) {
  bf16_t* pj = (bf16_t*)(p->ws + OFF_PJ);
  const int nit = 1024 + (need_ctx ? 32 : 0);
  for (int it = blockIdx.x; it < nit; it += gridDim.x) {
    int b, h, row0, nt;
    if (it < 1024) { b = it >> 8; h = (it >> 5) & 7; row0 = b * TPB + CTX + (it & 31) * 256; nt = TPB / 64; }
    else { const int q = it - 1024; b = q >> 3; h = q & 7; row0 = b * TPB; nt = CTX / 64; }
    __syncthreads();
    attn_body<128, 128, 0, 2>(pj + (size_t)row0 * 2560 + h * 128, 2560, pj + 1024 + (h >> 2) * 128, nullptr, pj + 1280 + (h >> 2) * 128, 2560, b * TPB,
                           pj + (size_t)row0 * 2560 + 1536 + h * 128, 2560, nt, 0, lds, tid, dummy);
  }
}
__device__ __forceinline__ void phase_att_mla(KP p, int need_ctx, int dummy, char* lds, const int tid) {
  bf16_t* pj = (bf16_t*)(p->ws + OFF_PJ); bf16_t* kvm = pj + (size_t)T * 2048; bf16_t* qm = (bf16_t*)(p->ws + OFF_QM);
  const int nit = 1024 + (need_ctx ? 32 : 0);
  for (int it = blockIdx.x; it < nit; it += gridDim.x) {
    int b, h, row0, nt;
    if (it < 1024) { b = it >> 8; h = (it >> 5) & 7; row0 = b * TPB + CTX + (it & 31) * 256; nt = TPB / 64; }
    else { const int q = it - 1024; b = q >> 3; h = q & 7; row0 = b * TPB; nt = CTX / 64; }
    __syncthreads();
    attn_body_seq<192, 128>(qm + (size_t)row0 * 1536 + h * 192, 1536, kvm + h * 256, pj + 768, kvm + h * 256 + 128, 2048, b * TPB,
                            pj + (size_t)row0 * 2048 + 832 + h * 128, 2048, nt, lds, tid, dummy);
  }
}
__device__ __forceinline__ void phase_att_na(KP p, int need_ctx, int dummy, char* lds, const int tid) {
  bf16_t* pj = (bf16_t*)(p->ws + OFF_PJ);
  float* bias_l = (float*)(lds + 2 * 8192 + 2 * 8192 + 8 * 64 * 4);
  const int nit = 2048 + (need_ctx ? 64 : 0);
  for (int it = blockIdx.x; it < nit; it += gridDim.x) {
    __syncthreads();
    if (it < 2048) {
      const int b = it >> 9, h = (it >> 5) & 15, r0 = (it & 31) * 4, row0 = b * TPB + CTX + r0 * 64;
      if (tid < 15 * 32) { const int ro = tid >> 5, co = tid & 31; bias_l[tid] = co < 31 ? p->in[IN_NA_RPB][(h * 15 + ro) * 31 + co] * 8.f : 0.f; }
      attn_body<64, 64, 1, 2>(pj + (size_t)row0 * 4096 + h * 64, 4096, pj + 1024 + h * 64, nullptr, pj + 2048 + h * 64, 4096, b * TPB,
                           pj + (size_t)row0 * 4096 + 3072 + h * 64, 4096, 16, r0, lds, tid, dummy);
    } else {
      const int q = it - 2048, b = q >> 4, h = q & 15, row0 = b * TPB;
      attn_body<64, 64, 0, 2>(pj + (size_t)row0 * 4096 + h * 64, 4096, pj + 1024 + h * 64, nullptr, pj + 2048 + h * 64, 4096, b * TPB,
                           pj + (size_t)row0 * 4096 + 3072 + h * 64, 4096, 4, 0, lds, tid, dummy);
    }
  }
}

#define XB_TMO      128
#define XB_XCNT(j)  (256  + 64 * (j))
#define XB_XSUB(j)  (1280 + 64 * (j))
#define XB_XGEN(j)  (2304 + 64 * (j))
#define XB_TOP      3328
#define XB_TOPGEN   3392
#define XCD_BAR_WORDS 3456
#define XB_SPIN_CAP (1u << 18)
__device__ __forceinline__ unsigned xb_ld(unsigned* p)              { return __hip_atomic_load(p, __ATOMIC_RELAXED, __HIP_MEMORY_SCOPE_AGENT); }
__device__ __forceinline__ unsigned xb_add(unsigned* p, unsigned v) { return __hip_atomic_fetch_add(p, v, __ATOMIC_RELAXED, __HIP_MEMORY_SCOPE_AGENT); }
__device__ __forceinline__ unsigned xb_xcc_id() { return (unsigned)__builtin_amdgcn_s_getreg((3 << 11) | 20) & 0xFu; }
#define XB_SPIN(cond, bar) do { unsigned _sp = 0; while (cond) { __builtin_amdgcn_s_sleep(1); \
    if ((++_sp & 255u) == 0u) { if (xb_ld(&(bar)[XB_TMO])) break; if (_sp > XB_SPIN_CAP) { atomicAdd(&(bar)[XB_TMO], 1u); break; } } } } while (0)
struct XcdBarrier { unsigned* bar; unsigned x; volatile LAS unsigned* st; };
__device__ __forceinline__ XcdBarrier xcd_barrier_post(unsigned* bar, volatile LAS unsigned* st) {
    XcdBarrier b; b.bar = bar; b.x = xb_xcc_id(); b.st = st;
    if (threadIdx.x == 0) (void)xb_add(&bar[XB_XCNT(b.x)], 1u);
    return b;
}
__device__ __forceinline__ void xcd_barrier_complete(unsigned* bar, unsigned x, unsigned& nloc, unsigned& nx) {
    const unsigned G = gridDim.x * gridDim.y * gridDim.z;
    unsigned sum, cnt, mine, sp = 0u;
    for (;;) {
        sum = 0u; cnt = 0u; mine = 0u;
#pragma unroll
        for (unsigned j = 0; j < 16; ++j) { const unsigned c = xb_ld(&bar[XB_XCNT(j)]); sum += c; cnt += (c > 0u) ? 1u : 0u; mine = (j == x) ? c : mine; }
        if (sum == G) break;
        __builtin_amdgcn_s_sleep(1);
        if ((++sp & 255u) == 0u) { if (xb_ld(&bar[XB_TMO])) break; if (sp > XB_SPIN_CAP) { atomicAdd(&bar[XB_TMO], 1u); break; } }
    }
    nloc = mine > 0u ? mine : 1u; nx = cnt > 0u ? cnt : 1u;
}
__device__ __forceinline__ void xcd_barrier(const XcdBarrier& b) {
    asm volatile("s_waitcnt vmcnt(0)" ::: "memory");
    __syncthreads();
    if (threadIdx.x == 0) {
        unsigned* bar = b.bar;
        __builtin_amdgcn_s_waitcnt(0);
        unsigned nloc = b.st[0], nx = b.st[1];
        if (nloc == 0u) { xcd_barrier_complete(bar, b.x, nloc, nx); b.st[0] = nloc; b.st[1] = nx; }
        const unsigned old = xb_add(&bar[XB_XSUB(b.x)], 1u);
        const unsigned gen = old / nloc;
        if (old + 1u == (gen + 1u) * nloc) {
            __builtin_amdgcn_fence(__ATOMIC_RELEASE, "agent");
            asm volatile("s_waitcnt vmcnt(0)" ::: "memory");
            const unsigned og = xb_add(&bar[XB_TOP], 1u);
            const unsigned tg = og / nx;
            if (og + 1u == (tg + 1u) * nx) xb_add(&bar[XB_TOPGEN], 1u);
            else XB_SPIN(xb_ld(&bar[XB_TOPGEN]) == tg, bar);
            __builtin_amdgcn_fence(__ATOMIC_ACQUIRE, "agent");
            xb_add(&bar[XB_XGEN(b.x)], 1u);
            asm volatile("s_waitcnt vmcnt(0)" ::: "memory");
        } else {
            XB_SPIN(xb_ld(&bar[XB_XGEN(b.x)]) == gen, bar);
            __builtin_amdgcn_fence(__ATOMIC_ACQUIRE, "agent");
            asm volatile("s_waitcnt vmcnt(0)" ::: "memory");
        }
    }
    __syncthreads();
}

__global__ void __launch_bounds__(NTHREADS, 2) fwd_megakernel(const Params p_unused) {
  extern __shared__ __attribute__((aligned(16))) unsigned char shm[];
  cg::grid_group grid = cg::this_grid();
  char* lds = (char*)shm;
  __shared__ uint4 xb_words;
  if (threadIdx.x == 0) xb_words = make_uint4(0u, 0u, 0u, 0u);
  __syncthreads();
  XcdBarrier xb;
  { KP p0 = (KP)__builtin_amdgcn_kernarg_segment_ptr(); xb = xcd_barrier_post((unsigned*)(p0->ws + OFF_BAR), (volatile LAS unsigned*)&xb_words); }
#ifndef PHM
#define PHM 0xffff
#endif
#define PH(k) if constexpr (((PHM) >> (k)) & 1)
  for (int oi = 0; oi < PROG.n; ++oi) {
    const Op op = PROG.ops[oi];
    int tid = threadIdx.x; asm volatile("" : "+v"(tid));
    KP p = (KP)__builtin_amdgcn_kernarg_segment_ptr(); asm volatile("" : "+s"(p));
    char* ws = p->ws;
    switch (op.type) {
      case OP_PRE: PH(0) phase_pre(p, lds, tid); break;
      case OP_MODFIN: PH(1) phase_modfin(p, tid); break;
      case OP_NORM: PH(2) phase_norm(p, op.i0, tid); break;
      case OP_GEMM_BF: case OP_GEMM_BF_NOSYNC: PH(3) {
        pg8::Gemm g{(const bf16_t*)(ws + op.a), (const bf16_t*)(ws + op.b), T, op.i0, op.i1, op.i2};
        pg8::StaticOrder S; S.init(T, op.i0, (int)gridDim.x, (int)blockIdx.x);
        pg8::EpiBf16 E{(bf16_t*)(ws + op.o), op.i0};
        pg8::gemm_phase<pg8::EpiBf16>((LAS unsigned char*)shm, g, S, E, tid);
      } break;
      case OP_GEMM_RES: PH(4) {
        pg8::Gemm g{(const bf16_t*)(ws + op.a), (const bf16_t*)(ws + op.b), T, DM, DM, op.i2};
        pg8::StaticOrder S; S.init(T, DM, (int)gridDim.x, (int)blockIdx.x);
        float* xsc = (float*)(ws + OFF_XSC); float* outp = p->out;
        pg8::EpiResid E{op.i0 == 0 ? p->in[IN_X] : (const float*)outp, op.i0 == 0 ? p->in[IN_CTX] : (const float*)xsc, outp, xsc, (const float*)(ws + OFF_MOD) + (size_t)op.i0 * 5 * 3072};
        pg8::gemm_phase<pg8::EpiResid>((LAS unsigned char*)shm, g, S, E, tid);
      } break;
      case OP_GQA_POST: PH(5) phase_gqa_post(p, op.i0, tid); break;
      case OP_ATT_GQA: PH(6) phase_att_gqa(p, op.i0, op.i1, lds, tid); break;
      case OP_ATT_NA: PH(7) phase_att_na(p, op.i0, op.i1, lds, tid); break;
      case OP_MLA_POST1: PH(8) phase_mla_post1(p, tid); break;
      case OP_MLA_POST2: PH(9) phase_mla_post2(p, tid); break;
      case OP_ATT_MLA: PH(10) phase_att_mla(p, op.i0, op.i1, lds, tid); break;
      case OP_FINAL: PH(11) phase_final(p, tid); break;
      default: break;
    }
    if (op.type == OP_GEMM_BF_NOSYNC) __syncthreads(); else if (oi == 0) grid.sync(); else xcd_barrier(xb);
  }
}

extern "C" void kernel_launch(void* const* d_in, const int* in_sizes, int n_in, void* d_out, int out_size, void* d_ws, size_t ws_size, hipStream_t stream) {
  static int grid_blocks = 0;
  if (!grid_blocks) {
    if (ws_size < WS_END) { fprintf(stderr, "kernel_launch: workspace too small: %zu < %zu\n", ws_size, (size_t)WS_END); return; }
    if (hipFuncSetAttribute((const void*)fwd_megakernel, hipFuncAttributeMaxDynamicSharedMemorySize, LDS_BYTES) != hipSuccess) { fprintf(stderr, "kernel_launch: hipFuncSetAttribute failed\n"); return; }
    int dev = 0, cus = 0, per_cu = 0;
    hipGetDevice(&dev);
    hipDeviceGetAttribute(&cus, hipDeviceAttributeMultiprocessorCount, dev);
    hipOccupancyMaxActiveBlocksPerMultiprocessor(&per_cu, fwd_megakernel, NTHREADS, LDS_BYTES);
    if (per_cu < 1) { fprintf(stderr, "kernel_launch: occupancy query returned %d\n", per_cu); return; }
    grid_blocks = cus;
  }
  Params p; memset(&p, 0, sizeof(p));
  if (n_in != N_IN) { fprintf(stderr, "kernel_launch: expected %d inputs, got %d\n", (int)N_IN, n_in); return; }
  for (int i = 0; i < N_IN; ++i) p.in[i] = (const float*)d_in[i];
  p.out = (float*)d_out; p.ws = (char*)d_ws;
  hipMemsetAsync((char*)d_ws + OFF_BAR, 0, XCD_BAR_WORDS * 4, stream);
  void* args[] = {&p};
  hipError_t e = hipLaunchCooperativeKernel((const void*)fwd_megakernel, dim3(grid_blocks), dim3(NTHREADS), args, LDS_BYTES, stream);
  if (e != hipSuccess) fprintf(stderr, "kernel_launch: cooperative launch failed: %s (grid %d)\n", hipGetErrorString(e), grid_blocks);
}
```

Before: 7.171 ms.

## Fuse Q norm/rope into attention, skip masked NA tiles, restructure norm and epilogue

Several changes land together. GQA's Q RMSNorm and axial rotary and MLA's Q rotary are now applied inside the attention body instead of separate post phases, and the MLA_POST2 phase is dropped. The pipelined attn_body is replaced by a unified sequential body that skips neighbourhood tiles entirely outside the window. Phase_norm handles four rows per wave with hoisted modulation, and the residual epilogue uses the permuted B layout with contiguous columns. The barrier state is rebuilt per op to reduce register pressure, and the PRE phase is hoisted before the loop. Correctness depends on the fused rotary matching the removed post phases, and dropping the double-buffered pipeline may lose overlap.

Measured after the change: 6.967 ms. 2.9% less time.

```diff
diff --git a/kernel.hip b/kernel.hip
--- a/kernel.hip
+++ b/kernel.hip
@@ -55,6 +55,10 @@
   if ((PROBE_DUP & 4) && type == OP_ATT_MLA) prog_add1(P, type, i0, 1, i2, a, b, o);
   if ((PROBE_DUP & 8) && type == OP_ATT_NA) prog_add1(P, type, i0, 1, i2, a, b, o);
   if ((PROBE_DUP & 16) && type == OP_NORM) prog_add1(P, type, i0, i1, i2, a, b, o);
+  if ((PROBE_DUP & 32) && type == OP_GEMM_RES && i0 == 0) prog_add1(P, type, i0, i1, i2, a, b, o);
+  if ((PROBE_DUP & 128) && type == OP_GQA_POST) prog_add1(P, type, i0, 1, i2, a, b, o);
+  if ((PROBE_DUP & 256) && (type == OP_MLA_POST1 || type == OP_FINAL)) prog_add1(P, type, i0, 1, i2, a, b, o);
+  if ((PROBE_DUP & 64) && type == OP_PRE) prog_add1(P, type, i0, i1, i2, a, b, o);
   prog_add1(P, type, i0, i1, i2, a, b, o);
 }
 constexpr Prog make_prog() {
@@ -68,7 +72,7 @@
     if (kind == 0) {
       prog_add(P, OP_GEMM_BF, 2560, 1024, 1024, hb, W + 2 * (W_GA_IN + (size_t)j * 2560 * 1024), pj);
       prog_add(P, OP_GQA_POST, j, 0, 0, 0, 0, 0);
-      prog_add(P, OP_ATT_GQA, need_ctx, 0, 0, 0, 0, 0);
+      prog_add(P, OP_ATT_GQA, need_ctx, 0, j, 0, 0, 0);
       prog_add(P, OP_GEMM_RES, i, 0, 2560, pj + 2 * 1536, W + 2 * (W_GA_OUT + (size_t)j * 1024 * 1024), 0);
     } else if (kind == 1) {
       prog_add(P, OP_GEMM_BF, 4096, 1024, 1024, hb, W + 2 * W_NA_IN, pj);
@@ -79,7 +83,6 @@
       prog_add(P, OP_MLA_POST1, 0, 0, 0, 0, 0, 0);
       prog_add(P, OP_GEMM_BF_NOSYNC, 1536, 512, 2048, pj, W + 2 * W_ML_UQ, qm);
       prog_add(P, OP_GEMM_BF, 2048, 256, 2048, pj + 2 * 512, W + 2 * W_ML_UKV, pj + (size_t)T * 2048 * 2);
-      prog_add(P, OP_MLA_POST2, 0, 0, 0, 0, 0, 0);
       prog_add(P, OP_ATT_MLA, need_ctx, 0, 0, 0, 0, 0);
       prog_add(P, OP_GEMM_RES, i, 0, 2048, pj + 2 * 832, W + 2 * W_ML_OUT, 0);
     }
@@ -154,19 +157,19 @@
   }
 };
 struct EpiResid {
-  static constexpr bool PERM = false;
+  static constexpr bool PERM = true;
   const float* res_lat; const float* res_ctx; float* out_lat; float* out_ctx; const float* mod;
   __device__ __forceinline__ void operator()(const f32x4 (&acc)[2][2][4][2], const Unit& u, int wr, int wc, int fr, int fq) const {
     const int b = u.pm / 33, lt = u.pm - b * 33;
     const float* rb; float* ob; const float* g;
     if (lt == 0) { rb = res_ctx + (size_t)b * CTX * DM; ob = out_ctx + (size_t)b * CTX * DM; g = mod + 4 * 3072 + 2048; }
     else { const size_t o = ((size_t)b * SEQ + (size_t)(lt - 1) * 256) * DM; rb = res_lat + o; ob = out_lat + o; g = mod + b * 3072 + 2048; }
-    const int lr0 = wr * 64 + fr, col0 = u.pn * BM + wc * 32 + 4 * fq;
+    const int lr0 = wr * 64 + fr, col0 = u.pn * BM + wc * 32 + 8 * fq;
     f32x4 gv[2][2];
 #pragma unroll
     for (int bj = 0; bj < 2; ++bj)
 #pragma unroll
-      for (int n = 0; n < 2; ++n) gv[bj][n] = *(const f32x4*)(g + col0 + bj * HALF + n * 16);
+      for (int n = 0; n < 2; ++n) gv[bj][n] = *(const f32x4*)(g + col0 + bj * HALF + n * 4);
 #pragma unroll
     for (int ai = 0; ai < 2; ++ai)
 #pragma unroll
@@ -174,8 +177,8 @@
 #pragma unroll
         for (int bj = 0; bj < 2; ++bj)
 #pragma unroll
-          for (int n = 0; n < 2; ++n) { const f32x4 r = *(const f32x4*)(rb + ro + bj * HALF + n * 16);
-            *(f32x4*)(ob + ro + bj * HALF + n * 16) = r + gv[bj][n] * acc[ai][bj][m][n]; } }
+          for (int n = 0; n < 2; ++n) { const f32x4 r = *(const f32x4*)(rb + ro + bj * HALF + n * 4);
+            *(f32x4*)(ob + ro + bj * HALF + n * 4) = r + gv[bj][n] * acc[ai][bj][m][n]; } }
   }
 };
 
@@ -355,14 +358,12 @@
   if constexpr (NCB == 4) { pv_one<NCB, 2>(o[2], vb, pa0, pa1, pa2, pa3); pv_one<NCB, 3>(o[3], vb, pa0, pa1, pa2, pa3); }
 }
 
-template <int DQK, int DV, int MODE, int SD>
-__device__ __forceinline__ void attn_body(const bf16_t* __restrict__ Qb, int ldq, const bf16_t* __restrict__ Kp, const bf16_t* __restrict__ K2p, const bf16_t* __restrict__ Vp, int ldk,
-                                          int krow_base, bf16_t* __restrict__ OG, int ldo, int NT, int na_r0, char* lds, int tid, int dummy) {
+template <int DQK, int DV, int MODE, int QPOST, int ldq, int ldk, int ldo>
+__device__ __forceinline__ void attn_body_seq(const bf16_t* __restrict__ Qb, const bf16_t* __restrict__ Kp, const bf16_t* __restrict__ K2p, const bf16_t* __restrict__ Vp,
+                                              int krow_base, bf16_t* __restrict__ OG, int NT, int na_r0, char* lds, int tid, int dummy, const float* qgain, const float2* qtab, int q_t0) {
   constexpr int NQ = DQK / 16, NCB = DV / 32, SHM_K = 64 * DQK * 2, SHM_V = 64 * DV * 2, RB = DQK * 2;
   constexpr int NKC = DQK / 64, NVC = DV / 64;
-  constexpr float SCALE = ScaleOf<DQK>::v;
   const int wid = tid >> 6, lane = tid & 63, r32 = lane & 31, hi = lane >> 5;
-  constexpr int SE = 0, SO = SD - 1;
   char* V_lds = lds; char* K_lds = lds + 2 * SHM_V;
   float* wsl = (float*)(lds + 2 * SHM_V + 2 * SHM_K) + wid * 64; float* li_l = wsl; float* al_l = wsl + 32;
   const float* bias_l = (const float*)(lds + 2 * SHM_V + 2 * SHM_K + 8 * 64 * 4);
@@ -372,29 +373,40 @@
   const bf16_t* Qw = Qb + (size_t)(wid * 32 + r32) * ldq + hi * 8;
 #pragma unroll
   for (int d0 = 0; d0 < NQ; ++d0) qr[d0] = *reinterpret_cast<const bf16x8*>(Qw + d0 * 16);
+  if constexpr (QPOST == 1) {
+    float xq[8][8]; float ss = 0;
+#pragma unroll
+    for (int d0 = 0; d0 < 8; ++d0)
+#pragma unroll
+      for (int j = 0; j < 8; ++j) { xq[d0][j] = bf2f(qr[d0][j]); ss += xq[d0][j] * xq[d0][j]; }
+    { auto rr = __builtin_amdgcn_permlane32_swap(__float_as_uint(ss), __float_as_uint(ss), false, false); ss = __uint_as_float(rr[0]) + __uint_as_float(rr[1]); }
+    const float rstd = rsqrtf(ss * (1.f / 128.f) + EPS);
+#pragma unroll
+    for (int d0 = 0; d0 < 8; ++d0) { const f32x4 g0 = *(const f32x4*)(qgain + d0 * 16 + hi * 8), g1 = *(const f32x4*)(qgain + d0 * 16 + hi * 8 + 4);
+#pragma unroll
+      for (int j = 0; j < 4; ++j) { xq[d0][j] *= rstd * g0[j]; xq[d0][4 + j] *= rstd * g1[j]; } }
+    if (q_t0 >= 0) { const int t = q_t0 + wid * 32 + r32, prow = t >> 6, pcol = t & 63;
+#pragma unroll
+      for (int dd = 0; dd < 4; ++dd) { const int d0 = (dd & 1) + (dd >> 1) * 4, pos = (dd >> 1) ? pcol : prow; const float2* tp = qtab + pos * 32 + (d0 & 1) * 16 + hi * 8;
+#pragma unroll
+        for (int j = 0; j < 8; ++j) { const float2 cs = tp[j]; const float x0 = xq[d0][j], x1 = xq[d0 + 2][j]; xq[d0][j] = x0 * cs.x - x1 * cs.y; xq[d0 + 2][j] = x1 * cs.x + x0 * cs.y; } } }
+#pragma unroll
+    for (int d0 = 0; d0 < 8; ++d0) qr[d0] = pack8(xq[d0]);
+  }
+  if constexpr (DQK == 192) {
+    if (q_t0 >= 0) { const int t = q_t0 + wid * 32 + r32, prow = t >> 6, pcol = t & 63;
+#pragma unroll
+      for (int ax = 0; ax < 2; ++ax) { const float2* tp = qtab + (ax ? pcol : prow) * 16 + hi * 8; float y0[8], y1[8];
+#pragma unroll
+        for (int j = 0; j < 8; ++j) { const float2 cs = tp[j]; const float x0 = bf2f(qr[8 + 2 * ax][j]), x1 = bf2f(qr[9 + 2 * ax][j]); y0[j] = x0 * cs.x - x1 * cs.y; y1[j] = x1 * cs.x + x0 * cs.y; }
+        qr[8 + 2 * ax] = pack8(y0); qr[9 + 2 * ax] = pack8(y1); } }
+  }
   const int sr = tid >> 4, sc = (tid & 15) * 8, sr8 = tid >> 3, sc8 = (tid & 7) * 8;
   const int vb0 = (int)(uintptr_t)V_lds + v_rd_base(lane);
-  struct { bf16x8 k[NKC], v[NVC]; } sr_[SD];
   auto tile_row = [&](int j) -> int {
     if constexpr (MODE == 0) return krow_base + j * 64;
     else { if (j < 4) return krow_base + j * 64; int kr = na_r0 - 8 + j; kr = kr < 0 ? 0 : (kr > 127 ? 127 : kr); return krow_base + CTX + kr * 64; }
   };
-#define SLOAD(i, j) do { const size_t kr_ = (size_t)tile_row(j);                                                                              \
-    if constexpr (DQK >= 128) { sr_[i].k[0] = *reinterpret_cast<const bf16x8*>(Kp + (kr_ + sr) * ldk + sc); sr_[i].k[1] = *reinterpret_cast<const bf16x8*>(Kp + (kr_ + 32 + sr) * ldk + sc); } \
-    if constexpr (DQK == 192) sr_[i].k[2] = *reinterpret_cast<const bf16x8*>(K2p + (kr_ + sr8) * ldk + sc8);                                 \
-    if constexpr (DQK == 64) sr_[i].k[0] = *reinterpret_cast<const bf16x8*>(Kp + (kr_ + sr8) * ldk + sc8);                                   \
-    if constexpr (DV == 128) { sr_[i].v[0] = *reinterpret_cast<const bf16x8*>(Vp + (kr_ + sr) * ldk + sc); sr_[i].v[1] = *reinterpret_cast<const bf16x8*>(Vp + (kr_ + 32 + sr) * ldk + sc); } \
-    else sr_[i].v[0] = *reinterpret_cast<const bf16x8*>(Vp + (kr_ + sr8) * ldk + sc8); } while (0)
-#define KSW(row, colB) ((row) * RB + ((colB) ^ (((row) & 7) << 4)))
-#define SWRITE(b, i) do {                                                                                                                       \
-    if constexpr (DV == 128) { *(bf16x8*)(V_lds + (b) * SHM_V + v_st<NCB>(sr, sc)) = sr_[i].v[0]; *(bf16x8*)(V_lds + (b) * SHM_V + v_st<NCB>(32 + sr, sc)) = sr_[i].v[1]; } \
-    else *(bf16x8*)(V_lds + (b) * SHM_V + v_st<NCB>(sr8, sc8)) = sr_[i].v[0];                                                                  \
-    if constexpr (DQK >= 128) { *(bf16x8*)(K_lds + (b) * SHM_K + KSW(sr, sc * 2)) = sr_[i].k[0]; *(bf16x8*)(K_lds + (b) * SHM_K + KSW(32 + sr, sc * 2)) = sr_[i].k[1]; } \
-    if constexpr (DQK == 192) *(bf16x8*)(K_lds + (b) * SHM_K + KSW(sr8, 256 + sc8 * 2)) = sr_[i].k[2];                                        \
-    if constexpr (DQK == 64) *(bf16x8*)(K_lds + (b) * SHM_K + KSW(sr8, sc8 * 2)) = sr_[i].k[0]; } while (0)
-#define SWAIT() asm volatile("s_waitcnt vmcnt(%0)" :: "n"(SD == 2 ? NKC + NVC : 0) : "memory")
-#define RESC(a) do { if (__any((a) < 1.f)) { if (hi == 0) al_l[r32] = (a); asm volatile("s_waitcnt lgkmcnt(0)" ::: "memory"); \
-    _Pragma("unroll") for (int d = 0; d < NCB; ++d) _Pragma("unroll") for (int r = 0; r < 16; ++r) o[d][r] *= al_l[crow(r, hi)]; } } while (0)
   auto na_mask = [&](f32x16& p0, f32x16& p1, int j) {
     if constexpr (MODE == 1) {
       if (j >= 4) {
@@ -419,68 +431,8 @@
       }
     }
   };
-  f32x16 pA0, pA1, pB0, pB1; float mnA, mnB, alA, alB; bf16x8 pa0, pa1, pa2, pa3;
-  SLOAD(SE, 0); asm volatile("s_waitcnt vmcnt(0)" ::: "memory"); SWRITE(0, SE); __syncthreads();
-  qkt<DQK>(pA0, pA1, K_lds, qr, r32, hi); na_mask(pA0, pA1, 0); partialSM<DQK>(pA0, pA1, m_reg, mnA, alA);
-  SLOAD(SO, 1); if constexpr (SD == 2) { if (2 < NT) SLOAD(SE, 2); }
-  SWAIT(); SWRITE(1, SO); __syncthreads();
-  for (int j = 1; j + 1 < NT; j += 2) {
-    SBAR(); qkt<DQK>(pB0, pB1, K_lds + SHM_K, qr, r32, hi);
-    finishSM(pA0, pA1, alA, l_reg, pa0, pa1, pa2, pa3); SBAR();
-    SLOAD(SO, j + SD); SBAR();
-    pv_all<NCB>(o, vb0, pa0, pa1, pa2, pa3); na_mask(pB0, pB1, j); partialSM<DQK>(pB0, pB1, m_reg, mnB, alB);
-    __syncthreads(); SWAIT(); SWRITE(0, SE);
-    RESC(alB); __syncthreads();
-    SBAR(); qkt<DQK>(pA0, pA1, K_lds, qr, r32, hi);
-    finishSM(pB0, pB1, alB, l_reg, pa0, pa1, pa2, pa3); SBAR();
-    if (SD == 1 || j + 3 < NT) SLOAD(SE, j + 1 + SD); SBAR();
-    pv_all<NCB>(o, vb0 + SHM_V, pa0, pa1, pa2, pa3); na_mask(pA0, pA1, j + 1); partialSM<DQK>(pA0, pA1, m_reg, mnA, alA);
-    __syncthreads(); SWAIT(); SWRITE(1, SO);
-    RESC(alA); __syncthreads();
-  }
-  SBAR(); qkt<DQK>(pB0, pB1, K_lds + SHM_K, qr, r32, hi);
-  finishSM(pA0, pA1, alA, l_reg, pa0, pa1, pa2, pa3); SBAR();
-  pv_all<NCB>(o, vb0, pa0, pa1, pa2, pa3); na_mask(pB0, pB1, NT - 1); partialSM<DQK>(pB0, pB1, m_reg, mnB, alB);
-  __syncthreads(); RESC(alB);
-  finishSM(pB0, pB1, alB, l_reg, pa0, pa1, pa2, pa3); SBAR();
-  pv_all<NCB>(o, vb0 + SHM_V, pa0, pa1, pa2, pa3);
-  if (dummy) { if (l_reg == 123.456f) OG[tid] = (bf16_t)(cvtpk(o[0][0], o[1][3]) & 0xffffu); return; }
-  if (hi == 0) li_l[r32] = l_reg; asm volatile("s_waitcnt lgkmcnt(0)" ::: "memory");
-  float rli[16];
-#pragma unroll
-  for (int r = 0; r < 16; ++r) rli[r] = __builtin_amdgcn_rcpf(li_l[crow(r, hi)]);
-  bf16_t* Ow = OG + (size_t)(wid * 32) * ldo;
-#pragma unroll
-  for (int r = 0; r < 16; ++r) { const int orow = crow(r, hi);
-#pragma unroll
-    for (int d0 = 0; d0 < NCB; ++d0) { bf16_t* pp = Ow + (size_t)orow * ldo + d0 * 32 + r32;
-      const float g = bf2f((short)*pp); const float v = o[d0][r] * rli[r] * silu_f(g);
-      *pp = (bf16_t)(cvtpk(v, v) & 0xffffu); } }
-#undef SLOAD
-#undef SWRITE
-#undef SWAIT
-#undef RESC
-#undef KSW
-}
-
-template <int DQK, int DV>
-__device__ __forceinline__ void attn_body_seq(const bf16_t* __restrict__ Qb, int ldq, const bf16_t* __restrict__ Kp, const bf16_t* __restrict__ K2p, const bf16_t* __restrict__ Vp, int ldk,
-                                              int krow_base, bf16_t* __restrict__ OG, int ldo, int NT, char* lds, int tid, int dummy) {
-  constexpr int NQ = DQK / 16, NCB = DV / 32, SHM_K = 64 * DQK * 2, SHM_V = 64 * DV * 2, RB = DQK * 2;
-  constexpr int NKC = DQK / 64, NVC = DV / 64;
-  const int wid = tid >> 6, lane = tid & 63, r32 = lane & 31, hi = lane >> 5;
-  char* V_lds = lds; char* K_lds = lds + 2 * SHM_V;
-  float* wsl = (float*)(lds + 2 * SHM_V + 2 * SHM_K) + wid * 64; float* li_l = wsl; float* al_l = wsl + 32;
-  float m_reg = -1e30f, l_reg = 0; f32x16 o[NCB]; bf16x8 qr[NQ];
-#pragma unroll
-  for (int d = 0; d < NCB; ++d) o[d] = f32x16{};
-  const bf16_t* Qw = Qb + (size_t)(wid * 32 + r32) * ldq + hi * 8;
-#pragma unroll
-  for (int d0 = 0; d0 < NQ; ++d0) qr[d0] = *reinterpret_cast<const bf16x8*>(Qw + d0 * 16);
-  const int sr = tid >> 4, sc = (tid & 15) * 8, sr8 = tid >> 3, sc8 = (tid & 7) * 8;
-  const int vb0 = (int)(uintptr_t)V_lds + v_rd_base(lane);
   bf16x8 sk[NKC], sv[NVC];
-#define SLOAD(j) do { const size_t kr_ = (size_t)(krow_base + (j) * 64);                                                                      \
+#define SLOAD(j) do { const size_t kr_ = (size_t)tile_row(j);                                                                      \
     if constexpr (DQK >= 128) { sk[0] = *reinterpret_cast<const bf16x8*>(Kp + (kr_ + sr) * ldk + sc); sk[1] = *reinterpret_cast<const bf16x8*>(Kp + (kr_ + 32 + sr) * ldk + sc); } \
     if constexpr (DQK == 192) sk[2] = *reinterpret_cast<const bf16x8*>(K2p + (kr_ + sr8) * ldk + sc8);                                       \
     if constexpr (DQK == 64) sk[0] = *reinterpret_cast<const bf16x8*>(Kp + (kr_ + sr8) * ldk + sc8);                                         \
@@ -498,8 +450,12 @@
     const int bsel = j & 1;
     if (j + 1 < NT) SLOAD(j + 1);
     SBAR();
+    bool skip = false;
+    if constexpr (MODE == 1) { if (j >= 4) { const int krraw = na_r0 - 8 + j, r = na_r0 + (wid >> 1); int rs = r - 4; rs = rs < 0 ? 0 : (rs > 120 ? 120 : rs); skip = (krraw < rs) || (krraw >= rs + 8); } }
+    if (!skip) {
     f32x16 p0, p1; float mn, al; bf16x8 pa0, pa1, pa2, pa3;
     qkt<DQK>(p0, p1, K_lds + bsel * SHM_K, qr, r32, hi);
+    na_mask(p0, p1, j);
     partialSM<DQK>(p0, p1, m_reg, mn, al);
     finishSM(p0, p1, al, l_reg, pa0, pa1, pa2, pa3);
     if (__any(al < 1.f)) { if (hi == 0) al_l[r32] = al; asm volatile("s_waitcnt lgkmcnt(0)" ::: "memory");
@@ -509,6 +465,7 @@
         for (int r = 0; r < 16; ++r) o[d][r] *= al_l[crow(r, hi)]; }
     SBAR();
     pv_all<NCB>(o, vb0 + bsel * SHM_V, pa0, pa1, pa2, pa3);
+    }
     if (j + 1 < NT) SWRITE(bsel ^ 1);
     __syncthreads();
   }
@@ -587,118 +544,157 @@
 __device__ __forceinline__ void phase_norm(KP p, int layer, const int tid) {
   const int lane = tid & 63, gw = blockIdx.x * 8 + (tid >> 6), nw = gridDim.x * 8;
   const float* mod = (const float*)(p->ws + OFF_MOD) + (size_t)layer * 5 * 3072; const float* g = p->in[IN_NORMG] + layer * DM; bf16_t* hb = (bf16_t*)(p->ws + OFF_HB);
-  for (int row = gw; row < T; row += nw) {
-    const float* xr = res_src(p, layer, row);
-    const int b = row / TPB, j = row - b * TPB; const float* m = mod + (j < CTX ? 4 : b) * 3072;
-    f32x4 v[4]; float ss = 0;
-#pragma unroll
-    for (int i = 0; i < 4; ++i) { v[i] = *(const f32x4*)(xr + i * 256 + lane * 4); ss += v[i][0] * v[i][0] + v[i][1] * v[i][1] + v[i][2] * v[i][2] + v[i][3] * v[i][3]; }
-    ss = wave_sum(ss); const float rstd = rsqrtf(ss * (1.f / DM) + EPS);
-#pragma unroll
-    for (int i = 0; i < 4; ++i) { const int col = i * 256 + lane * 4; const f32x4 gg = *(const f32x4*)(g + col), sh = *(const f32x4*)(m + col), scl = *(const f32x4*)(m + 1024 + col);
-      float y[4];
-#pragma unroll
-      for (int e = 0; e < 4; ++e) y[e] = v[i][e] * rstd * gg[e] * (1.f + scl[e]) + sh[e];
-      u32x2 w = {cvtpk(y[0], y[1]), cvtpk(y[2], y[3])}; *(u32x2*)(hb + (size_t)row * DM + col) = w; }
-  }
-}
-__device__ __forceinline__ void phase_final(KP p, const int tid) {
+  for (int row0 = gw * 4; row0 < T; row0 += nw * 4) {
+    f32x4 v[4][4];
+#pragma unroll
+    for (int r = 0; r < 4; ++r) { const float* xr = res_src(p, layer, row0 + r);
+#pragma unroll
+      for (int i = 0; i < 4; ++i) v[r][i] = *(const f32x4*)(xr + i * 256 + lane * 4); }
+    const int b = row0 / TPB, j = row0 - b * TPB; const float* m = mod + (j < CTX ? 4 : b) * 3072;
+    f32x4 gm[4], sh[4];
+#pragma unroll
+    for (int i = 0; i < 4; ++i) { const int col = i * 256 + lane * 4; const f32x4 gg = *(const f32x4*)(g + col), scl = *(const f32x4*)(m + 1024 + col); sh[i] = *(const f32x4*)(m + col); gm[i] = gg * (1.f + scl); }
+#pragma unroll
+    for (int r = 0; r < 4; ++r) {
+      float ss = 0;
+#pragma unroll
+      for (int i = 0; i < 4; ++i) ss += v[r][i][0] * v[r][i][0] + v[r][i][1] * v[r][i][1] + v[r][i][2] * v[r][i][2] + v[r][i][3] * v[r][i][3];
+      ss = wave_sum(ss); const float rstd = rsqrtf(ss * (1.f / DM) + EPS);
+#pragma unroll
+      for (int i = 0; i < 4; ++i) { const int col = i * 256 + lane * 4; const f32x4 y = v[r][i] * rstd * gm[i] + sh[i];
+        u32x2 w = {cvtpk(y[0], y[1]), cvtpk(y[2], y[3])}; *(u32x2*)(hb + (size_t)(row0 + r) * DM + col) = w; }
+    }
+  }
+}
+__device__ __forceinline__ void phase_final(KP p, int dummy, const int tid) {
   const int lane = tid & 63, gw = blockIdx.x * 8 + (tid >> 6), nw = gridDim.x * 8;
-  for (int row = gw; row < NB * SEQ; row += nw) {
-    float* xr = p->out + (size_t)row * DM; f32x4 v[4]; float ss = 0;
-#pragma unroll
-    for (int i = 0; i < 4; ++i) { v[i] = *(const f32x4*)(xr + i * 256 + lane * 4); ss += v[i][0] * v[i][0] + v[i][1] * v[i][1] + v[i][2] * v[i][2] + v[i][3] * v[i][3]; }
-    ss = wave_sum(ss); const float rstd = rsqrtf(ss * (1.f / DM) + EPS);
-#pragma unroll
-    for (int i = 0; i < 4; ++i) { const int col = i * 256 + lane * 4; const f32x4 gg = *(const f32x4*)(p->in[IN_FINALG] + col); *(f32x4*)(xr + col) = v[i] * rstd * gg; }
-  }
-}
-__device__ __forceinline__ void phase_gqa_post(KP p, int j, const int tid) {
+  const float* outp = p->out; float* dstp = dummy ? (float*)(p->ws + OFF_PJ) : p->out; const float* fg = p->in[IN_FINALG];
+  f32x4 gg[4];
+#pragma unroll
+  for (int i = 0; i < 4; ++i) gg[i] = *(const f32x4*)(fg + i * 256 + lane * 4);
+  for (int row0 = gw * 4; row0 < NB * SEQ; row0 += nw * 4) {
+    f32x4 v[4][4];
+#pragma unroll
+    for (int r = 0; r < 4; ++r)
+#pragma unroll
+      for (int i = 0; i < 4; ++i) v[r][i] = *(const f32x4*)(outp + (size_t)(row0 + r) * DM + i * 256 + lane * 4);
+#pragma unroll
+    for (int r = 0; r < 4; ++r) {
+      float ss = 0;
+#pragma unroll
+      for (int i = 0; i < 4; ++i) ss += v[r][i][0] * v[r][i][0] + v[r][i][1] * v[r][i][1] + v[r][i][2] * v[r][i][2] + v[r][i][3] * v[r][i][3];
+      ss = wave_sum(ss); const float rstd = rsqrtf(ss * (1.f / DM) + EPS);
+#pragma unroll
+      for (int i = 0; i < 4; ++i) *(f32x4*)(dstp + (size_t)(row0 + r) * DM + i * 256 + lane * 4) = v[r][i] * rstd * gg[i];
+    }
+  }
+}
+__device__ __forceinline__ void phase_gqa_post(KP p, int j, int dummy, const int tid) {
   const int lane = tid & 63, gw = blockIdx.x * 8 + (tid >> 6), nw = gridDim.x * 8, g4 = lane >> 4, i = lane & 15;
-  bf16_t* pj = (bf16_t*)(p->ws + OFF_PJ); const float2* tab = (const float2*)(p->ws + OFF_TABA);
-  const float* qg = p->in[IN_GA_QG] + j * 128; const float* kg = p->in[IN_GA_KG] + j * 128;
-  for (int wi = gw; wi < T * 10 / 4; wi += nw) {
-    const int hv = wi * 4 + g4, row = hv / 10, h = hv - row * 10;
-    bf16_t* ptr = pj + (size_t)row * 2560 + h * 128 + i * 8;
-    const bf16x8 raw = *(const bf16x8*)ptr; float x[8]; float ss = 0;
-#pragma unroll
-    for (int e = 0; e < 8; ++e) { x[e] = bf2f(raw[e]); ss += x[e] * x[e]; }
-    ss += __shfl_xor(ss, 1); ss += __shfl_xor(ss, 2); ss += __shfl_xor(ss, 4); ss += __shfl_xor(ss, 8);
-    const float rstd = rsqrtf(ss * (1.f / 128.f) + EPS); const float* gn = (h < 8 ? qg : kg) + i * 8;
-#pragma unroll
-    for (int e = 0; e < 8; ++e) x[e] = x[e] * rstd * gn[e];
-    const int b = row / TPB, jj = row - b * TPB; const bool lat = jj >= CTX; const int t = jj - CTX;
-    const int axis = i >> 3, half = (i >> 2) & 1, pos = lat ? (axis ? (t & 63) : (t >> 6)) : 0;
-    float y[8];
-#pragma unroll
-    for (int e = 0; e < 8; ++e) { const float xp = __shfl_xor(x[e], 4); const float2 cs = tab[pos * 32 + (i & 3) * 8 + e];
-      y[e] = lat ? (half ? x[e] * cs.x + xp * cs.y : x[e] * cs.x - xp * cs.y) : x[e]; }
-    *(bf16x8*)ptr = pack8(y);
-  }
-}
-__device__ __forceinline__ void phase_mla_post1(KP p, const int tid) {
+  bf16_t* pj = (bf16_t*)(p->ws + (dummy ? OFF_QM : OFF_PJ)); const int ldp = dummy ? 1280 : 2560; const float2* tab = (const float2*)(p->ws + OFF_TABA);
+  const float* kg = p->in[IN_GA_KG] + j * 128 + i * 8;
+  float gk[8];
+#pragma unroll
+  for (int e = 0; e < 8; ++e) gk[e] = kg[e];
+  const int axis = i >> 3, half = (i >> 2) & 1;
+  for (int wi0 = gw * 4; wi0 < T * 2 / 4; wi0 += nw * 4) {
+    bf16x8 raw[4]; bf16_t* ptr[4]; int rw[4];
+#pragma unroll
+    for (int u = 0; u < 4; ++u) { const int hv = (wi0 + u) * 4 + g4; rw[u] = hv >> 1; ptr[u] = pj + (size_t)rw[u] * ldp + 1024 + (hv & 1) * 128 + i * 8; raw[u] = *(const bf16x8*)ptr[u]; }
+#pragma unroll
+    for (int u = 0; u < 4; ++u) {
+      float x[8]; float ss = 0;
+#pragma unroll
+      for (int e = 0; e < 8; ++e) { x[e] = bf2f(raw[u][e]); ss += x[e] * x[e]; }
+      ss += __shfl_xor(ss, 1); ss += __shfl_xor(ss, 2); ss += __shfl_xor(ss, 4); ss += __shfl_xor(ss, 8);
+      const float rstd = rsqrtf(ss * (1.f / 128.f) + EPS);
+#pragma unroll
+      for (int e = 0; e < 8; ++e) x[e] = x[e] * rstd * gk[e];
+      const int b = rw[u] / TPB, jj = rw[u] - b * TPB; const bool lat = jj >= CTX; const int t = jj - CTX;
+      const int pos = lat ? (axis ? (t & 63) : (t >> 6)) : 0;
+      float y[8];
+#pragma unroll
+      for (int e = 0; e < 8; ++e) { const float xp = __shfl_xor(x[e], 4); const float2 cs = tab[pos * 32 + (i & 3) * 8 + e];
+        y[e] = lat ? (half ? x[e] * cs.x + xp * cs.y : x[e] * cs.x - xp * cs.y) : x[e]; }
+      *(bf16x8*)ptr[u] = pack8(y);
+    }
+  }
+}
+__device__ __forceinline__ void phase_mla_post1(KP p, int dummy, const int tid) {
   const int lane = tid & 63, gw = blockIdx.x * 8 + (tid >> 6), nw = gridDim.x * 8;
-  bf16_t* pj = (bf16_t*)(p->ws + OFF_PJ); const float2* tab = (const float2*)(p->ws + OFF_TABM); const float* qgp = p->in[IN_ML_QG]; const float* kvgp = p->in[IN_ML_KVG];
-  for (int row = gw; row < T; row += nw) {
-    bf16_t* pr = pj + (size_t)row * 2048;
-    { const bf16x8 raw = *(const bf16x8*)(pr + lane * 8); float x[8]; float ss = 0;
-#pragma unroll
-      for (int e = 0; e < 8; ++e) { x[e] = bf2f(raw[e]); ss += x[e] * x[e]; }
-      ss = wave_sum(ss); const float rstd = rsqrtf(ss * (1.f / 512.f) + EPS);
-#pragma unroll
-      for (int e = 0; e < 8; ++e) x[e] = x[e] * rstd * qgp[lane * 8 + e];
-      *(bf16x8*)(pr + lane * 8) = pack8(x); }
-    { const int l2 = lane & 31; const bf16x8 raw = *(const bf16x8*)(pr + 512 + l2 * 8); float x[8]; float ss = 0;
-#pragma unroll
-      for (int e = 0; e < 8; ++e) { x[e] = bf2f(raw[e]); ss += x[e] * x[e]; }
-      ss = wave_sum(ss) * 0.5f; const float rstd = rsqrtf(ss * (1.f / 256.f) + EPS);
-#pragma unroll
-      for (int e = 0; e < 8; ++e) x[e] = x[e] * rstd * kvgp[l2 * 8 + e];
-      if (lane < 32) *(bf16x8*)(pr + 512 + l2 * 8) = pack8(x); }
-    { const int b = row / TPB, jj = row - b * TPB; const bool lat = jj >= CTX; const int t = jj - CTX;
-      const int l3 = lane & 7; const bf16x8 raw = *(const bf16x8*)(pr + 768 + l3 * 8);
-      const int axis = l3 >> 2, half = (l3 >> 1) & 1, pos = lat ? (axis ? (t & 63) : (t >> 6)) : 0; float y[8];
-#pragma unroll
-      for (int e = 0; e < 8; ++e) { const float x = bf2f(raw[e]); const float xp = __shfl_xor(x, 2); const float2 cs = tab[pos * 16 + (l3 & 1) * 8 + e];
-        y[e] = half ? x * cs.x + xp * cs.y : x * cs.x - xp * cs.y; }
-      if (lat && lane < 8) *(bf16x8*)(pr + 768 + l3 * 8) = pack8(y); }
+  bf16_t* pj = (bf16_t*)(p->ws + (dummy ? OFF_HB : OFF_PJ)); const int ldp = dummy ? 1024 : 2048; const float2* tab = (const float2*)(p->ws + OFF_TABM); const float* qgp = p->in[IN_ML_QG]; const float* kvgp = p->in[IN_ML_KVG];
+  const int l2 = lane & 31, l3 = lane & 7;
+  float gq[8], gkv[8];
+#pragma unroll
+  for (int e = 0; e < 8; ++e) { gq[e] = qgp[lane * 8 + e]; gkv[e] = kvgp[l2 * 8 + e]; }
+  for (int row0 = gw * 2; row0 < T; row0 += nw * 2) {
+    bf16x8 rq[2], rkv[2], rr[2];
+#pragma unroll
+    for (int u = 0; u < 2; ++u) { bf16_t* pr = pj + (size_t)(row0 + u) * ldp; rq[u] = *(const bf16x8*)(pr + lane * 8); rkv[u] = *(const bf16x8*)(pr + 512 + l2 * 8); rr[u] = *(const bf16x8*)(pr + 768 + l3 * 8); }
+#pragma unroll
+    for (int u = 0; u < 2; ++u) {
+      const int row = row0 + u; bf16_t* pr = pj + (size_t)row * ldp;
+      { float x[8]; float ss = 0;
+#pragma unroll
+        for (int e = 0; e < 8; ++e) { x[e] = bf2f(rq[u][e]); ss += x[e] * x[e]; }
+        ss = wave_sum(ss); const float rstd = rsqrtf(ss * (1.f / 512.f) + EPS);
+#pragma unroll
+        for (int e = 0; e < 8; ++e) x[e] = x[e] * rstd * gq[e];
+        *(bf16x8*)(pr + lane * 8) = pack8(x); }
+      { float x[8]; float ss = 0;
+#pragma unroll
+        for (int e = 0; e < 8; ++e) { x[e] = bf2f(rkv[u][e]); ss += x[e] * x[e]; }
+        ss = wave_sum(ss) * 0.5f; const float rstd = rsqrtf(ss * (1.f / 256.f) + EPS);
+#pragma unroll
+        for (int e = 0; e < 8; ++e) x[e] = x[e] * rstd * gkv[e];
+        if (lane < 32) *(bf16x8*)(pr + 512 + l2 * 8) = pack8(x); }
+      { const int b = row / TPB, jj = row - b * TPB; const bool lat = jj >= CTX; const int t = jj - CTX;
+        const int axis = l3 >> 2, half = (l3 >> 1) & 1, pos = lat ? (axis ? (t & 63) : (t >> 6)) : 0; float y[8];
+#pragma unroll
+        for (int e = 0; e < 8; ++e) { const float x = bf2f(rr[u][e]); const float xp = __shfl_xor(x, 2); const float2 cs = tab[pos * 16 + (l3 & 1) * 8 + e];
+          y[e] = half ? x * cs.x + xp * cs.y : x * cs.x - xp * cs.y; }
+        if (lat && lane < 8) *(bf16x8*)(pr + 768 + l3 * 8) = pack8(y); }
+    }
   }
 }
 __device__ __forceinline__ void phase_mla_post2(KP p, const int tid) {
   const int lane = tid & 63, gw = blockIdx.x * 8 + (tid >> 6), nw = gridDim.x * 8, h = lane >> 3, i = lane & 7;
   bf16_t* qm = (bf16_t*)(p->ws + OFF_QM); const float2* tab = (const float2*)(p->ws + OFF_TABM);
-  for (int lr = gw; lr < NB * SEQ; lr += nw) {
-    const int b = lr >> 13, t = lr & 8191; const size_t row = (size_t)b * TPB + CTX + t;
-    bf16_t* ptr = qm + row * 1536 + h * 192 + 128 + i * 8; const bf16x8 raw = *(const bf16x8*)ptr;
-    const int axis = i >> 2, half = (i >> 1) & 1, pos = axis ? (t & 63) : (t >> 6); float y[8];
-#pragma unroll
-    for (int e = 0; e < 8; ++e) { const float x = bf2f(raw[e]); const float xp = __shfl_xor(x, 2); const float2 cs = tab[pos * 16 + (i & 1) * 8 + e];
-      y[e] = half ? x * cs.x + xp * cs.y : x * cs.x - xp * cs.y; }
-    *(bf16x8*)ptr = pack8(y);
-  }
-}
-__device__ __forceinline__ void phase_att_gqa(KP p, int need_ctx, int dummy, char* lds, const int tid) {
-  bf16_t* pj = (bf16_t*)(p->ws + OFF_PJ);
+  const int axis = i >> 2, half = (i >> 1) & 1;
+  for (int lr0 = gw * 4; lr0 < NB * SEQ; lr0 += nw * 4) {
+    bf16x8 raw[4]; bf16_t* ptr[4];
+#pragma unroll
+    for (int u = 0; u < 4; ++u) { const int lr = lr0 + u, b = lr >> 13, t = lr & 8191; ptr[u] = qm + ((size_t)b * TPB + CTX + t) * 1536 + h * 192 + 128 + i * 8; raw[u] = *(const bf16x8*)ptr[u]; }
+#pragma unroll
+    for (int u = 0; u < 4; ++u) { const int t = (lr0 + u) & 8191, pos = axis ? (t & 63) : (t >> 6); float y[8];
+#pragma unroll
+      for (int e = 0; e < 8; ++e) { const float x = bf2f(raw[u][e]); const float xp = __shfl_xor(x, 2); const float2 cs = tab[pos * 16 + (i & 1) * 8 + e];
+        y[e] = half ? x * cs.x + xp * cs.y : x * cs.x - xp * cs.y; }
+      *(bf16x8*)ptr[u] = pack8(y); }
+  }
+}
+__device__ __forceinline__ void phase_att_gqa(KP p, int need_ctx, int dummy, int jl, char* lds, const int tid) {
+  bf16_t* pj = (bf16_t*)(p->ws + OFF_PJ); const float* qgain = p->in[IN_GA_QG] + jl * 128;
   const int nit = 1024 + (need_ctx ? 32 : 0);
   for (int it = blockIdx.x; it < nit; it += gridDim.x) {
-    int b, h, row0, nt;
-    if (it < 1024) { b = it >> 8; h = (it >> 5) & 7; row0 = b * TPB + CTX + (it & 31) * 256; nt = TPB / 64; }
-    else { const int q = it - 1024; b = q >> 3; h = q & 7; row0 = b * TPB; nt = CTX / 64; }
-    __syncthreads();
-    attn_body<128, 128, 0, 2>(pj + (size_t)row0 * 2560 + h * 128, 2560, pj + 1024 + (h >> 2) * 128, nullptr, pj + 1280 + (h >> 2) * 128, 2560, b * TPB,
-                           pj + (size_t)row0 * 2560 + 1536 + h * 128, 2560, nt, 0, lds, tid, dummy);
+    int b, h, row0, nt, qt0;
+    if (it < 1024) { b = it >> 8; h = (it >> 5) & 7; row0 = b * TPB + CTX + (it & 31) * 256; nt = TPB / 64; qt0 = (it & 31) * 256; }
+    else { const int q = it - 1024; b = q >> 3; h = q & 7; row0 = b * TPB; nt = CTX / 64; qt0 = -1; }
+    __syncthreads();
+    attn_body_seq<128, 128, 0, 1, 2560, 2560, 2560>(pj + (size_t)row0 * 2560 + h * 128, pj + 1024 + (h >> 2) * 128, nullptr, pj + 1280 + (h >> 2) * 128, b * TPB,
+                           pj + (size_t)row0 * 2560 + 1536 + h * 128, nt, 0, lds, tid, dummy, qgain, (const float2*)(p->ws + OFF_TABA), qt0);
   }
 }
 __device__ __forceinline__ void phase_att_mla(KP p, int need_ctx, int dummy, char* lds, const int tid) {
   bf16_t* pj = (bf16_t*)(p->ws + OFF_PJ); bf16_t* kvm = pj + (size_t)T * 2048; bf16_t* qm = (bf16_t*)(p->ws + OFF_QM);
   const int nit = 1024 + (need_ctx ? 32 : 0);
   for (int it = blockIdx.x; it < nit; it += gridDim.x) {
-    int b, h, row0, nt;
-    if (it < 1024) { b = it >> 8; h = (it >> 5) & 7; row0 = b * TPB + CTX + (it & 31) * 256; nt = TPB / 64; }
-    else { const int q = it - 1024; b = q >> 3; h = q & 7; row0 = b * TPB; nt = CTX / 64; }
-    __syncthreads();
-    attn_body_seq<192, 128>(qm + (size_t)row0 * 1536 + h * 192, 1536, kvm + h * 256, pj + 768, kvm + h * 256 + 128, 2048, b * TPB,
-                            pj + (size_t)row0 * 2048 + 832 + h * 128, 2048, nt, lds, tid, dummy);
+    int b, h, row0, nt, qt0;
+    if (it < 1024) { b = it >> 8; h = (it >> 5) & 7; row0 = b * TPB + CTX + (it & 31) * 256; nt = TPB / 64; qt0 = (it & 31) * 256; }
+    else { const int q = it - 1024; b = q >> 3; h = q & 7; row0 = b * TPB; nt = CTX / 64; qt0 = -1; }
+    __syncthreads();
+    attn_body_seq<192, 128, 0, 0, 1536, 2048, 2048>(qm + (size_t)row0 * 1536 + h * 192, kvm + h * 256, pj + 768, kvm + h * 256 + 128, b * TPB,
+                            pj + (size_t)row0 * 2048 + 832 + h * 128, nt, 0, lds, tid, dummy, nullptr, (const float2*)(p->ws + OFF_TABM), qt0);
   }
 }
 __device__ __forceinline__ void phase_att_na(KP p, int need_ctx, int dummy, char* lds, const int tid) {
@@ -707,15 +703,16 @@
   const int nit = 2048 + (need_ctx ? 64 : 0);
   for (int it = blockIdx.x; it < nit; it += gridDim.x) {
     __syncthreads();
+    int ntl = it < 2048 ? 16 : 4; asm volatile("" : "+s"(ntl));
     if (it < 2048) {
       const int b = it >> 9, h = (it >> 5) & 15, r0 = (it & 31) * 4, row0 = b * TPB + CTX + r0 * 64;
       if (tid < 15 * 32) { const int ro = tid >> 5, co = tid & 31; bias_l[tid] = co < 31 ? p->in[IN_NA_RPB][(h * 15 + ro) * 31 + co] * 8.f : 0.f; }
-      attn_body<64, 64, 1, 2>(pj + (size_t)row0 * 4096 + h * 64, 4096, pj + 1024 + h * 64, nullptr, pj + 2048 + h * 64, 4096, b * TPB,
-                           pj + (size_t)row0 * 4096 + 3072 + h * 64, 4096, 16, r0, lds, tid, dummy);
+      attn_body_seq<64, 64, 1, 0, 4096, 4096, 4096>(pj + (size_t)row0 * 4096 + h * 64, pj + 1024 + h * 64, nullptr, pj + 2048 + h * 64, b * TPB,
+                           pj + (size_t)row0 * 4096 + 3072 + h * 64, ntl, r0, lds, tid, dummy, nullptr, nullptr, -1);
     } else {
       const int q = it - 2048, b = q >> 4, h = q & 15, row0 = b * TPB;
-      attn_body<64, 64, 0, 2>(pj + (size_t)row0 * 4096 + h * 64, 4096, pj + 1024 + h * 64, nullptr, pj + 2048 + h * 64, 4096, b * TPB,
-                           pj + (size_t)row0 * 4096 + 3072 + h * 64, 4096, 4, 0, lds, tid, dummy);
+      attn_body_seq<64, 64, 0, 0, 4096, 4096, 4096>(pj + (size_t)row0 * 4096 + h * 64, pj + 1024 + h * 64, nullptr, pj + 2048 + h * 64, b * TPB,
+                           pj + (size_t)row0 * 4096 + 3072 + h * 64, ntl, 0, lds, tid, dummy, nullptr, nullptr, -1);
     }
   }
 }
@@ -752,10 +749,10 @@
     }
     nloc = mine > 0u ? mine : 1u; nx = cnt > 0u ? cnt : 1u;
 }
-__device__ __forceinline__ void xcd_barrier(const XcdBarrier& b) {
+__device__ __forceinline__ void xcd_barrier(const XcdBarrier& b, const int tid) {
     asm volatile("s_waitcnt vmcnt(0)" ::: "memory");
     __syncthreads();
-    if (threadIdx.x == 0) {
+    if (tid == 0) {
         unsigned* bar = b.bar;
         __builtin_amdgcn_s_waitcnt(0);
         unsigned nloc = b.st[0], nx = b.st[1];
@@ -786,21 +783,23 @@
   cg::grid_group grid = cg::this_grid();
   char* lds = (char*)shm;
   __shared__ uint4 xb_words;
+  const int wave_s = __builtin_amdgcn_readfirstlane((int)(threadIdx.x >> 6));
   if (threadIdx.x == 0) xb_words = make_uint4(0u, 0u, 0u, 0u);
   __syncthreads();
-  XcdBarrier xb;
-  { KP p0 = (KP)__builtin_amdgcn_kernarg_segment_ptr(); xb = xcd_barrier_post((unsigned*)(p0->ws + OFF_BAR), (volatile LAS unsigned*)&xb_words); }
+  { KP p0 = (KP)__builtin_amdgcn_kernarg_segment_ptr(); (void)xcd_barrier_post((unsigned*)(p0->ws + OFF_BAR), (volatile LAS unsigned*)&xb_words);
+    phase_pre(p0, lds, (int)threadIdx.x); }
+  grid.sync();
 #ifndef PHM
 #define PHM 0xffff
 #endif
 #define PH(k) if constexpr (((PHM) >> (k)) & 1)
-  for (int oi = 0; oi < PROG.n; ++oi) {
+  for (int oi = 1; oi < PROG.n; ++oi) {
     const Op op = PROG.ops[oi];
-    int tid = threadIdx.x; asm volatile("" : "+v"(tid));
+    unsigned zz = 0u; asm volatile("" : "+v"(zz));
+    int tid = wave_s * 64 + (int)__builtin_amdgcn_mbcnt_hi(~0u, __builtin_amdgcn_mbcnt_lo(~0u, zz)); asm volatile("" : "+v"(tid));
     KP p = (KP)__builtin_amdgcn_kernarg_segment_ptr(); asm volatile("" : "+s"(p));
     char* ws = p->ws;
     switch (op.type) {
-      case OP_PRE: PH(0) phase_pre(p, lds, tid); break;
       case OP_MODFIN: PH(1) phase_modfin(p, tid); break;
       case OP_NORM: PH(2) phase_norm(p, op.i0, tid); break;
       case OP_GEMM_BF: case OP_GEMM_BF_NOSYNC: PH(3) {
@@ -816,16 +815,17 @@
         pg8::EpiResid E{op.i0 == 0 ? p->in[IN_X] : (const float*)outp, op.i0 == 0 ? p->in[IN_CTX] : (const float*)xsc, outp, xsc, (const float*)(ws + OFF_MOD) + (size_t)op.i0 * 5 * 3072};
         pg8::gemm_phase<pg8::EpiResid>((LAS unsigned char*)shm, g, S, E, tid);
       } break;
-      case OP_GQA_POST: PH(5) phase_gqa_post(p, op.i0, tid); break;
-      case OP_ATT_GQA: PH(6) phase_att_gqa(p, op.i0, op.i1, lds, tid); break;
+      case OP_GQA_POST: PH(5) phase_gqa_post(p, op.i0, op.i1, tid); break;
+      case OP_ATT_GQA: PH(6) phase_att_gqa(p, op.i0, op.i1, op.i2, lds, tid); break;
       case OP_ATT_NA: PH(7) phase_att_na(p, op.i0, op.i1, lds, tid); break;
-      case OP_MLA_POST1: PH(8) phase_mla_post1(p, tid); break;
+      case OP_MLA_POST1: PH(8) phase_mla_post1(p, op.i1, tid); break;
       case OP_MLA_POST2: PH(9) phase_mla_post2(p, tid); break;
       case OP_ATT_MLA: PH(10) phase_att_mla(p, op.i0, op.i1, lds, tid); break;
-      case OP_FINAL: PH(11) phase_final(p, tid); break;
+      case OP_FINAL: PH(11) phase_final(p, op.i1, tid); break;
       default: break;
     }
-    if (op.type == OP_GEMM_BF_NOSYNC) __syncthreads(); else if (oi == 0) grid.sync(); else xcd_barrier(xb);
+    if (op.type == OP_GEMM_BF_NOSYNC) __syncthreads(); else { XcdBarrier xb; xb.bar = (unsigned*)(ws + OFF_BAR); xb.x = xb_xcc_id(); xb.st = (volatile LAS unsigned*)&xb_words; xcd_barrier(xb, tid);
+      if (PROBE_DUP & 512) { xcd_barrier(xb, tid); xcd_barrier(xb, tid); } }
   }
 }
 
```
